# Kernel tuning notes

Measured on AMD Instinct MI355X. Metric: run time of the kernel, lower is better.

Reference implementation:

```python
"""Hybrid conditioned decoder trunk: 4 interleaved layers (FoX forgetting attention / chunked causal gMLP),
each followed by a causal depthwise-conv gated FFN; adaLN conditioning on every sub-layer; final RMSNorm.

Inputs:  x (BATCH, SEQ, D_MODEL) float32, c (BATCH, D_MODEL) float32, plus parameters.
Output:  (BATCH, SEQ, D_MODEL)
"""
import jax, jax.numpy as jnp
from jax import lax

D_MODEL = 2048
BATCH = 8
SEQ = 4096
DEPTH = 4

N_MIXERS = 2
N_A = (DEPTH + 1) // 2
N_B = DEPTH // 2
HEAD_DIM = 128
N_HEADS = D_MODEL // HEAD_DIM
Q_BLOCK = 128
CHUNK = 128
D_GM = D_MODEL
GM_GROUP = 128
N_GM_GROUPS = D_GM // GM_GROUP
D_FF = 5504
CONV_W = 3
EPS = 1e-6


def rms_norm(x, g):
    xf = x.astype(jnp.float32)
    y = xf * lax.rsqrt(jnp.mean(xf * xf, axis=-1, keepdims=True) + EPS)
    return (y * g.astype(jnp.float32)).astype(x.dtype)


def modulate(h, shift, scale):
    return h * (1 + scale[:, None, :]) + shift[:, None, :]


def fox_attention(h, w_in, b_f, w_o):
    """Forgetting attention: softmax(q k^T / sqrt(d) + F_t - F_s) v, F = cumsum(log sigmoid(forget logits))."""
    B, S, D = h.shape
    proj = h @ w_in
    q = proj[..., :D].reshape(B, S, N_HEADS, HEAD_DIM).transpose(0, 2, 1, 3)
    k = proj[..., D:2 * D].reshape(B, S, N_HEADS, HEAD_DIM).transpose(0, 2, 1, 3)
    v = proj[..., 2 * D:3 * D].reshape(B, S, N_HEADS, HEAD_DIM).transpose(0, 2, 1, 3)
    f_logit = (proj[..., 3 * D:] + b_f).astype(jnp.float32)
    log_f = jax.nn.log_sigmoid(f_logit)
    F = jnp.cumsum(log_f, axis=1).transpose(0, 2, 1)
    scale = HEAD_DIM ** -0.5
    outs = []
    for i in range(S // Q_BLOCK):
        lo, hi = i * Q_BLOCK, (i + 1) * Q_BLOCK
        qb = q[:, :, lo:hi]
        kb = k[:, :, :hi]
        vb = v[:, :, :hi]
        s = jnp.einsum('bhqd,bhkd->bhqk', qb, kb).astype(jnp.float32) * scale
        s = s + F[:, :, lo:hi, None] - F[:, :, None, :hi]
        q_pos = lo + jnp.arange(Q_BLOCK)
        k_pos = jnp.arange(hi)
        mask = k_pos[None, :] <= q_pos[:, None]
        s = jnp.where(mask, s, -jnp.inf)
        p = jax.nn.softmax(s, axis=-1).astype(v.dtype)
        outs.append(jnp.einsum('bhqk,bhkd->bhqd', p, vb))
    o = jnp.concatenate(outs, axis=2)
    o = o.transpose(0, 2, 1, 3).reshape(B, S, D)
    return o @ w_o


def chunked_gmlp(h, w_in, v_g, w_s, b_s, w_o):
    """gMLP spatial gating within 128-position chunks: u * (W_s v + b), W_s causal lower-triangular per group."""
    B, S, _ = h.shape
    z = jax.nn.gelu(h @ w_in)
    u, v = z[..., :D_GM], z[..., D_GM:]
    v = rms_norm(v, v_g)
    vc = v.reshape(B, S // CHUNK, CHUNK, N_GM_GROUPS, GM_GROUP)
    causal = jnp.tril(jnp.ones((CHUNK, CHUNK), dtype=w_s.dtype))
    w = w_s * causal[None]
    sv = jnp.einsum('gts,bnsgd->bntgd', w, vc)
    sv = sv + b_s.T[None, None, :, :, None]
    gated = u * sv.reshape(B, S, D_GM)
    return gated @ w_o


def conv_ffn(h, w_in, conv_w, conv_b, w_out):
    """Gated MLP with causal depthwise conv (width 3) between up-projection and activation."""
    a = h @ w_in
    S = a.shape[1]
    ap = jnp.pad(a, ((0, 0), (CONV_W - 1, 0), (0, 0)))
    a = (conv_w[0] * ap[:, 0:S] + conv_w[1] * ap[:, 1:S + 1]
         + conv_w[2] * ap[:, 2:S + 2] + conv_b)
    gate, up = a[..., :D_FF], a[..., D_FF:]
    return (jax.nn.silu(gate) * up) @ w_out


def setup_inputs(seed: int = 0) -> dict:
    key = jax.random.key(seed)
    ks = jax.random.split(key, 24)
    f32 = jnp.float32
    nrm = lambda k, shape, s: jax.random.normal(k, shape, f32) * s
    D = D_MODEL
    return {
        "x": nrm(ks[0], (BATCH, SEQ, D), 1.0),
        "c": nrm(ks[1], (BATCH, D), 1.0),
        "mod_w": nrm(ks[2], (DEPTH, D, 6 * D), 0.5 * D ** -0.5),
        "mod_b": nrm(ks[3], (DEPTH, 6 * D), 0.02),
        "mix_norm_g": 1.0 + nrm(ks[4], (DEPTH, D), 0.02),
        "ffn_norm_g": 1.0 + nrm(ks[5], (DEPTH, D), 0.02),
        "attn_w_in": nrm(ks[6], (N_A, D, 3 * D + N_HEADS), D ** -0.5),
        "attn_b_f": jax.random.uniform(ks[7], (N_A, N_HEADS), f32, 1.0, 6.0),
        "attn_w_o": nrm(ks[8], (N_A, D, D), D ** -0.5),
        "gm_w_in": nrm(ks[9], (N_B, D, 2 * D_GM), D ** -0.5),
        "gm_v_g": 1.0 + nrm(ks[10], (N_B, D_GM), 0.02),
        "gm_w_s": nrm(ks[11], (N_B, N_GM_GROUPS, CHUNK, CHUNK), CHUNK ** -0.5),
        "gm_b_s": 1.0 + nrm(ks[12], (N_B, N_GM_GROUPS, CHUNK), 0.1),
        "gm_w_o": nrm(ks[13], (N_B, D_GM, D), D_GM ** -0.5),
        "ffn_w_in": nrm(ks[14], (DEPTH, D, 2 * D_FF), D ** -0.5),
        "ffn_conv_w": nrm(ks[15], (DEPTH, CONV_W, 2 * D_FF), CONV_W ** -0.5),
        "ffn_conv_b": nrm(ks[16], (DEPTH, 2 * D_FF), 0.02),
        "ffn_w_out": nrm(ks[17], (DEPTH, D_FF, D), D_FF ** -0.5),
        "final_g": 1.0 + nrm(ks[18], (D,), 0.02),
    }


def reference(x, c, mod_w, mod_b, mix_norm_g, ffn_norm_g, attn_w_in, attn_b_f, attn_w_o,
              gm_w_in, gm_v_g, gm_w_s, gm_b_s, gm_w_o, ffn_w_in, ffn_conv_w, ffn_conv_b,
              ffn_w_out, final_g):
    c_act = jax.nn.silu(c)
    for i in range(DEPTH):
        mod = c_act @ mod_w[i] + mod_b[i]
        sh1, sc1, g1, sh2, sc2, g2 = jnp.split(mod, 6, axis=-1)
        h = modulate(rms_norm(x, mix_norm_g[i]), sh1, sc1)
        j = i // N_MIXERS
        if i % N_MIXERS == 0:
            y = fox_attention(h, attn_w_in[j], attn_b_f[j], attn_w_o[j])
        else:
            y = chunked_gmlp(h, gm_w_in[j], gm_v_g[j], gm_w_s[j], gm_b_s[j], gm_w_o[j])
        x = x + g1[:, None, :] * y
        h = modulate(rms_norm(x, ffn_norm_g[i]), sh2, sc2)
        x = x + g2[:, None, :] * conv_ffn(h, ffn_w_in[i], ffn_conv_w[i], ffn_conv_b[i], ffn_w_out[i])
    return rms_norm(x, final_g)
```

## Files before the change

kernel.hip:

```cpp
#include <hip/hip_runtime.h>
#include <hip/hip_bf16.h>
#include <cstdio>
#include <cstdint>
__device__ __forceinline__ int ltid() { int t = (int)threadIdx.x; asm volatile("" : "+v"(t)); return t; }
namespace pg8 {
#define PG8_LAS __attribute__((address_space(3)))
typedef unsigned short bf16_t;
typedef short bf16x8 __attribute__((ext_vector_type(8)));
typedef float f32x4 __attribute__((ext_vector_type(4)));
typedef unsigned u32x4 __attribute__((ext_vector_type(4)));
constexpr int BM = 256, BK = 64, HALF = 128, HTB = HALF * BK * 2  , STAGE_BYTES = 8 * HTB, NXCD = 8, WGM = 8;

__host__ __device__ __forceinline__ int lds_byte(int r, int c) { const int st = (r >> 4) * 2 + (c >> 5), rr = r & 15, cc = c & 31, ob = rr * 64 + cc * 2; return st * 1024 + (ob ^ (((ob >> 9) & 1) << 5)); }
__host__ __device__ __forceinline__ void stage_rc(int b, int& R, int& C) { const int st = b / 1024, sb = b % 1024, swz = sb ^ (((sb >> 9) & 1) << 5); R = (st >> 1) * 16 + swz / 64; C = (st & 1) * 32 + (swz % 64) / 2; }
__host__ __device__ __forceinline__ int perm32(int rho) { const int n = rho >> 4, i = rho & 15; return 8 * (i >> 2) + 4 * n + (i & 3); }

struct Unit { int pm, pn; };
struct Gemm { const bf16_t* A; const bf16_t* Bt; int M, N, K; };

struct StaticOrder {
    int nM, nN, nwg, G, c;
    __host__ __device__ void init(int M, int N, int G_, int c_) { nM = M / BM; nN = N / BM; nwg = nM * nN; G = G_; c = c_; }
    __host__ __device__ bool next(int i, Unit& u) const {
        const long L = (long)i * G + c; if (L >= nwg) return false;
        int wgid = (int)L; { const int q = nwg / NXCD, r = nwg % NXCD, xcd = wgid % NXCD, off = wgid / NXCD; wgid = (xcd < r ? xcd * (q + 1) : r * (q + 1) + (xcd - r) * q) + off; }
        const int nig = WGM * nN, gid = wgid / nig, fm = gid * WGM, gsz = (nM - fm) < WGM ? (nM - fm) : WGM;
        u.pm = fm + ((wgid % nig) % gsz); u.pn = (wgid % nig) / gsz; return true;
    }
    __device__ __forceinline__ void a_ready(const Unit&) const {}
    __device__ __forceinline__ void done(const Unit&) const {}
};
__device__ __forceinline__ unsigned cvt_pk_bf16(float lo, float hi) { unsigned r; asm volatile("v_cvt_pk_bf16_f32 %0, %1, %2" : "=v"(r) : "v"(lo), "v"(hi)); return r; }
typedef float f32x2 __attribute__((ext_vector_type(2)));
__device__ __forceinline__ f32x2 gelu_pk(f32x2 v) {
    const f32x2 av = __builtin_elementwise_abs(v), d = av * 0.2316418882f + 1.0f;
    f32x2 t; t.x = __builtin_amdgcn_rcpf(d.x); t.y = __builtin_amdgcn_rcpf(d.y);
    f32x2 q = t * 0.5307027145f + (-0.7265760135f); q = q * t + 0.7107068705f; q = q * t + (-0.142248368f); q = q * t + 0.127414796f; q = q * t;
    const f32x2 s = (v * v) * (-0.72134752044f);
    f32x2 e; e.x = __builtin_amdgcn_exp2f(s.x); e.y = __builtin_amdgcn_exp2f(s.y);
    const f32x2 m = v * (q * e), r = v - m;
    f32x2 o; o.x = v.x < 0.f ? m.x : r.x; o.y = v.y < 0.f ? m.y : r.y; return o;
}

__device__ __forceinline__ float gelu_tanh1(float v) {
    const float u = v * (0.7978845608f + 0.0356774081f * v * v);
    const float e = __builtin_amdgcn_exp2f(u * -2.8853900818f);
    return v * __builtin_amdgcn_rcpf(1.0f + e);
}
template <int ACT  > struct EpiStore {
    static constexpr bool PERM = true, AFTER_DRAIN = false;
    bf16_t* O; int ldc;
    __device__ __forceinline__ void operator()(const f32x4 (&acc)[2][2][4][2], const Unit& u, int wr, int wc, int fr, int fq) const {
        const int row0 = u.pm * BM + wr * 64 + fr, col0 = u.pn * BM + wc * 32 + 8 * fq;
#pragma unroll
        for (int ai = 0; ai < 2; ++ai)
#pragma unroll
            for (int m = 0; m < 4; ++m) { bf16_t* rowp = O + (size_t)(row0 + ai * HALF + m * 16) * ldc + col0;
#pragma unroll
                for (int bj = 0; bj < 2; ++bj) { f32x4 v0 = acc[ai][bj][m][0], v1 = acc[ai][bj][m][1];
                    if (ACT == 1) {
#pragma unroll
                        for (int j = 0; j < 4; ++j) { v0[j] = gelu_tanh1(v0[j]); v1[j] = gelu_tanh1(v1[j]); } }
                    u32x4 w; w.x = cvt_pk_bf16(v0[0], v0[1]); w.y = cvt_pk_bf16(v0[2], v0[3]); w.z = cvt_pk_bf16(v1[0], v1[1]); w.w = cvt_pk_bf16(v1[2], v1[3]);
                    *(u32x4*)(rowp + bj * HALF) = w; } }
    }
};
struct EpiQKV {
    static constexpr bool PERM = true, AFTER_DRAIN = false;
    bf16_t* QKV; size_t tstride; float qscale;
    __device__ __forceinline__ void operator()(const f32x4 (&acc)[2][2][4][2], const Unit& u, int wr, int wc, int fr, int fq) const {
        const int tok0 = u.pm * BM, b = tok0 >> 12, s0 = (tok0 & 4095) + wr * 64 + fr;
        const int colt = u.pn * BM, t = colt >> 11, hd0 = (colt & 2047) >> 7;
        bf16_t* base = QKV + (size_t)t * tstride; const float sc = t == 0 ? qscale : 1.0f;
#pragma unroll
        for (int bj = 0; bj < 2; ++bj) { bf16_t* hb = base + ((size_t)(b * 16 + hd0 + bj) * 4096 + s0) * 128 + wc * 32 + 8 * fq;
#pragma unroll
            for (int ai = 0; ai < 2; ++ai)
#pragma unroll
                for (int m = 0; m < 4; ++m) { const f32x4 v0 = acc[ai][bj][m][0] * sc, v1 = acc[ai][bj][m][1] * sc;
                    u32x4 w; w.x = cvt_pk_bf16(v0[0], v0[1]); w.y = cvt_pk_bf16(v0[2], v0[3]); w.z = cvt_pk_bf16(v1[0], v1[1]); w.w = cvt_pk_bf16(v1[2], v1[3]);
                    *(u32x4*)(hb + (size_t)(ai * HALF + m * 16) * 128) = w; } }
    }
};
struct EpiRes {
    static constexpr bool PERM = false, AFTER_DRAIN = false;
    const float* xin; float* xout; const float* gate; int gpitch;
    __device__ __forceinline__ void operator()(const f32x4 (&acc)[2][2][4][2], const Unit& u, int wr, int wc, int fr, int fq) const {
        const int row0 = u.pm * BM + wr * 64 + fr, col0 = u.pn * BM + wc * 32 + 4 * fq, b = (u.pm * BM) >> 12;
        f32x4 gv[2][2];
#pragma unroll
        for (int bj = 0; bj < 2; ++bj)
#pragma unroll
            for (int n = 0; n < 2; ++n) gv[bj][n] = *(const f32x4*)(gate + (size_t)b * gpitch + col0 + bj * HALF + n * 16);
#pragma unroll
        for (int ai = 0; ai < 2; ++ai)
#pragma unroll
            for (int m = 0; m < 4; ++m) { const size_t off = (size_t)(row0 + ai * HALF + m * 16) * 2048 + col0;
#pragma unroll
                for (int bj = 0; bj < 2; ++bj)
#pragma unroll
                    for (int n = 0; n < 2; ++n) { const f32x4 xo = *(const f32x4*)(xin + off + bj * HALF + n * 16);
                        *(f32x4*)(xout + off + bj * HALF + n * 16) = xo + gv[bj][n] * acc[ai][bj][m][n]; }
                asm volatile("" ::: "memory"); }
    }
};
__device__ __forceinline__ int f2i(float v) { return __builtin_bit_cast(int, v); }
__device__ __forceinline__ float i2f(int v) { return __builtin_bit_cast(float, v); }
template <int SH> __device__ __forceinline__ float dpp_ror(float v) { return i2f(__builtin_amdgcn_update_dpp(0, f2i(v), 0x120 + SH, 0xf, 0xf, true)); }
template <int SH> __device__ __forceinline__ float dpp_shr_fill(float fill, float cur) { return i2f(__builtin_amdgcn_update_dpp(f2i(fill), f2i(cur), 0x110 + SH, 0xf, 0xf, false)); }
struct EpiConv {
    static constexpr bool PERM = true, AFTER_DRAIN = false;
    bf16_t* ACT; const float* cw; const float* cb; float* HALO; PG8_LAS float* X;
    __device__ __forceinline__ void operator()(f32x4 (&acc)[2][2][4][2], const Unit& u, int wr, int wc, int fr, int fq) const {
        const int tcol = wc * 32 + 8 * fq, ch0 = u.pn * 128 + tcol;
#if defined(MK_KREP) && MK_KREP > 1
#pragma unroll
        for (int ai = 0; ai < 2; ++ai)
#pragma unroll
            for (int bj = 0; bj < 2; ++bj)
#pragma unroll
                for (int m = 0; m < 4; ++m)
#pragma unroll
                    for (int n = 0; n < 2; ++n) acc[ai][bj][m][n] *= (1.0f / MK_KREP);
#endif
        if (fr >= 14) {
#pragma unroll
            for (int ai = 0; ai < 2; ++ai)
#pragma unroll
                for (int bj = 0; bj < 2; ++bj)
#pragma unroll
                    for (int n = 0; n < 2; ++n) *(PG8_LAS f32x4*)(X + (((ai * 2 + wr) * 2 + (fr - 14)) * 256) + bj * 128 + tcol + 4 * n) = acc[ai][bj][3][n];
            if (wr == 1) {
#pragma unroll
                for (int bj = 0; bj < 2; ++bj)
#pragma unroll
                    for (int n = 0; n < 2; ++n) *(f32x4*)(HALO + ((size_t)u.pm * 4 + 2 + (fr - 14)) * 11008 + bj * 5504 + ch0 + 4 * n) = acc[1][bj][3][n]; }
        }
        if (fr < 2 && wr == 0) {
#pragma unroll
            for (int bj = 0; bj < 2; ++bj)
#pragma unroll
                for (int n = 0; n < 2; ++n) *(f32x4*)(HALO + ((size_t)u.pm * 4 + fr) * 11008 + bj * 5504 + ch0 + 4 * n) = acc[0][bj][0][n]; }
        asm volatile("s_waitcnt lgkmcnt(0)" ::: "memory"); __builtin_amdgcn_s_barrier(); asm volatile("" ::: "memory");
#pragma unroll
        for (int bj = 0; bj < 2; ++bj) {
            f32x4 w0[2], w1[2], w2[2], bb[2];
#pragma unroll
            for (int n = 0; n < 2; ++n) { const float* p = cw + bj * 5504 + ch0 + 4 * n; w0[n] = *(const f32x4*)p; w1[n] = *(const f32x4*)(p + 11008); w2[n] = *(const f32x4*)(p + 2 * 11008); bb[n] = *(const f32x4*)(cb + bj * 5504 + ch0 + 4 * n); }
            __builtin_amdgcn_sched_barrier(0);
#pragma unroll
            for (int ai = 0; ai < 2; ++ai) { const int g = ai * 2 + wr;
#pragma unroll
                for (int n = 0; n < 2; ++n) {
                    f32x4 h1 = (f32x4){0.f, 0.f, 0.f, 0.f}, h2 = h1;
                    if (g > 0) { h1 = *(const PG8_LAS f32x4*)(X + (((g - 1) * 2 + 1) * 256) + bj * 128 + tcol + 4 * n); h2 = *(const PG8_LAS f32x4*)(X + (((g - 1) * 2 + (fr & 1)) * 256) + bj * 128 + tcol + 4 * n); }
#pragma unroll
                    for (int m = 3; m >= 0; --m) { const f32x4 x = acc[ai][bj][m][n]; f32x4 r;
#pragma unroll
                        for (int e = 0; e < 4; ++e) { float f1, f2;
                            if (m > 0) { const float xp = acc[ai][bj][m - 1][n][e]; f1 = dpp_ror<1>(xp); f2 = dpp_ror<2>(xp); } else { f1 = h1[e]; f2 = h2[e]; }
                            const float p1 = dpp_shr_fill<1>(f1, x[e]), p2 = dpp_shr_fill<2>(f2, x[e]);
                            r[e] = bb[n][e] + w2[n][e] * x[e] + w1[n][e] * p1 + w0[n][e] * p2; }
                        asm volatile("" : "+v"(r));
                        acc[ai][bj][m][n] = r; }
                    __builtin_amdgcn_sched_barrier(0); } }
        }
        const int row0 = u.pm * BM + wr * 64 + fr;
#pragma unroll
        for (int ai = 0; ai < 2; ++ai)
#pragma unroll
            for (int m = 0; m < 4; ++m) { f32x4 o[2];
#pragma unroll
                for (int n = 0; n < 2; ++n)
#pragma unroll
                    for (int e = 0; e < 4; ++e) { const float gt = acc[ai][0][m][n][e]; o[n][e] = gt * __builtin_amdgcn_rcpf(1.0f + __builtin_amdgcn_exp2f(gt * -1.4426950408889634f)) * acc[ai][1][m][n][e]; }
                u32x4 w; w.x = cvt_pk_bf16(o[0][0], o[0][1]); w.y = cvt_pk_bf16(o[0][2], o[0][3]); w.z = cvt_pk_bf16(o[1][0], o[1][1]); w.w = cvt_pk_bf16(o[1][2], o[1][3]);
                *(u32x4*)(ACT + (size_t)(row0 + ai * HALF + m * 16) * 5504 + ch0) = w; }
    }
};
template <class Epi, class Sched, bool ALIGN_EPI = false, bool SP2 = false, int KREP = 1>
__device__ __forceinline__ void gemm_phase(PG8_LAS unsigned char* lds, const Gemm g, const Sched& S, const Epi& E) {
    const int tid = ltid(), wid = __builtin_amdgcn_readfirstlane(tid >> 6), lane = tid & 63, wr = wid >> 2, wc = wid & 3, fr = lane & 15, fq = lane >> 4;
    const int K = g.K, nt = K / BK;
    unsigned voffA[2], voffB[2];
#pragma unroll
    for (int i = 0; i < 2; ++i) { int R, C; stage_rc(tid * 16 + i * 8192, R, C); const int Rb = Epi::PERM ? ((R & ~31) + perm32(R & 31)) : R;
        voffA[i] = (unsigned)(R * K + C) * 2u; voffB[i] = (unsigned)(Rb * K + C) * 2u; }
    const size_t kstep = (size_t)(BK * 2);
    const size_t hstep = (size_t)HALF * K * 2;
    const size_t tstep = 2 * hstep;
    const unsigned ldsw = (unsigned)wid * 1024u;
    const int aoff = lds_byte(wr * 64 + fr, fq * 8), boff = lds_byte(wc * 32 + fr, fq * 8);
#define PG8_SA(b, h) (((b) * 2 + (h)) * HTB)
#define PG8_SB(b, h) ((4 + (b) * 2 + (h)) * HTB)
#define PG8_STAGE(bufoff, gbase, voff) do { _Pragma("unroll") for (int _i = 0; _i < 2; ++_i) \
        __builtin_amdgcn_global_load_lds((const unsigned*)((const char*)(gbase) + (voff)[_i]), (PG8_LAS unsigned*)(lds + (bufoff) + ldsw + _i * 8192), 16, 0, 0); } while (0)
#define PG8_LDA(dst, b, h) do { _Pragma("unroll") for (int m = 0; m < 4; ++m) _Pragma("unroll") for (int k = 0; k < 2; ++k) dst[m][k] = *(const PG8_LAS bf16x8*)(lds + PG8_SA(b, h) + aoff + m * 2048 + k * 1024); } while (0)
#define PG8_LDB(dst, b, h) do { _Pragma("unroll") for (int n = 0; n < 2; ++n) _Pragma("unroll") for (int k = 0; k < 2; ++k) dst[n][k] = *(const PG8_LAS bf16x8*)(lds + PG8_SB(b, h) + boff + n * 2048 + k * 1024); } while (0)
#define PG8_MMA(ai, bj, At, Bt) do { __builtin_amdgcn_s_setprio(1); _Pragma("unroll") for (int m = 0; m < 4; ++m) _Pragma("unroll") for (int n = 0; n < 2; ++n) _Pragma("unroll") for (int k = 0; k < 2; ++k) \
        acc[ai][bj][m][n] = __builtin_amdgcn_mfma_f32_16x16x32_bf16(Bt[n][k], At[m][k], acc[ai][bj][m][n], 0, 0, 0); __builtin_amdgcn_s_setprio(0); } while (0)
#define PG8_WAIT_V(n) asm volatile("s_waitcnt vmcnt(" #n ")" ::: "memory")
#define PG8_WAIT_L(n) asm volatile("s_waitcnt lgkmcnt(" #n ")" ::: "memory")
#define PG8_BAR __builtin_amdgcn_s_barrier()
#define PG8_SCHED __builtin_amdgcn_sched_barrier(0)
    Unit cur, nxt; int ui = 0;
    if (!S.next(0, cur)) return;
    f32x4 acc[2][2][4][2];
#pragma unroll
    for (int a = 0; a < 2; ++a)
#pragma unroll
        for (int b = 0; b < 2; ++b)
#pragma unroll
            for (int m = 0; m < 4; ++m)
#pragma unroll
                for (int n = 0; n < 2; ++n) acc[a][b][m][n] = (f32x4){0.f, 0.f, 0.f, 0.f};
    bf16x8 At[4][2], B0[2][2], B1[2][2];
    const char* cA = (const char*)g.A + (size_t)cur.pm * tstep; const char* cB = (const char*)g.Bt + (size_t)cur.pn * tstep;
    S.a_ready(cur);
    if constexpr (SP2) {
        PG8_STAGE(PG8_SB(0, 0), cB, voffB); PG8_STAGE(PG8_SB(0, 1), cB + hstep, voffB); PG8_STAGE(PG8_SA(0, 0), cA, voffA); PG8_STAGE(PG8_SA(0, 1), cA + hstep, voffA);
        if (wr == 1) PG8_BAR;
        PG8_WAIT_V(2); PG8_BAR;
        PG8_STAGE(PG8_SB(1, 0), cB + kstep, voffB); PG8_STAGE(PG8_SA(1, 0), cA + kstep, voffA); PG8_STAGE(PG8_SB(1, 1), cB + hstep + kstep, voffB);
        PG8_WAIT_V(6); PG8_BAR;
    } else {
        PG8_STAGE(PG8_SB(0, 0), cB, voffB); PG8_STAGE(PG8_SA(0, 0), cA, voffA); PG8_STAGE(PG8_SB(0, 1), cB + hstep, voffB); PG8_STAGE(PG8_SA(0, 1), cA + hstep, voffA);
        if (wr == 1) PG8_BAR;
        PG8_WAIT_V(4); PG8_BAR;
        PG8_STAGE(PG8_SB(1, 0), cB + kstep, voffB); PG8_STAGE(PG8_SA(1, 0), cA + kstep, voffA); PG8_STAGE(PG8_SB(1, 1), cB + hstep + kstep, voffB);
        PG8_WAIT_V(6); PG8_BAR;
    }
    for (;;) {
        const bool has_next = S.next(ui + 1, nxt);
        const char* nA = has_next ? (const char*)g.A + (size_t)nxt.pm * tstep : cA; const char* nB = has_next ? (const char*)g.Bt + (size_t)nxt.pn * tstep : cB;
        for (int t = 0; t < nt * KREP; t += 2) {
            const bool last = (t == nt * KREP - 2);
            const int t1w = KREP > 1 ? ((t + 1) & (nt - 1)) : t + 1, t2w = KREP > 1 ? ((t + 2) & (nt - 1)) : t + 2;
            const char* a1 = cA + (size_t)t1w * kstep;
            const char* a2 = last ? nA : cA + (size_t)t2w * kstep; const char* b2 = last ? nB : cB + (size_t)t2w * kstep;
            const char* a3 = a2 + kstep; const char* b3 = b2 + kstep;
            if (last && has_next) S.a_ready(nxt);
            if constexpr (SP2) {
            PG8_LDB(B0, 0, 0); PG8_LDB(B1, 0, 1); PG8_SCHED; PG8_LDA(At, 0, 0); PG8_STAGE(PG8_SA(1, 1), a1 + hstep, voffA);
            PG8_WAIT_V(8); PG8_WAIT_L(0); PG8_BAR; PG8_MMA(0, 0, At, B0); PG8_MMA(0, 1, At, B1); PG8_BAR; PG8_SCHED;
            PG8_LDA(At, 0, 1); PG8_STAGE(PG8_SB(0, 0), b2, voffB); PG8_STAGE(PG8_SB(0, 1), b2 + hstep, voffB); PG8_STAGE(PG8_SA(0, 0), a2, voffA);
            PG8_WAIT_V(8); PG8_WAIT_L(0); PG8_BAR; PG8_MMA(1, 0, At, B0); PG8_MMA(1, 1, At, B1); PG8_BAR; PG8_SCHED;
            PG8_LDB(B0, 1, 0); PG8_LDB(B1, 1, 1); PG8_SCHED; PG8_LDA(At, 1, 0); PG8_STAGE(PG8_SA(0, 1), a2 + hstep, voffA);
            PG8_WAIT_V(8); PG8_WAIT_L(0); PG8_BAR; PG8_MMA(0, 0, At, B0); PG8_MMA(0, 1, At, B1); PG8_BAR; PG8_SCHED;
            PG8_LDA(At, 1, 1); PG8_STAGE(PG8_SB(1, 0), b3, voffB); PG8_STAGE(PG8_SB(1, 1), b3 + hstep, voffB); PG8_STAGE(PG8_SA(1, 0), a3, voffA);
            PG8_WAIT_V(8); PG8_WAIT_L(0); PG8_BAR; PG8_MMA(1, 0, At, B0); PG8_MMA(1, 1, At, B1); PG8_BAR; PG8_SCHED;
            } else {
            PG8_LDB(B0, 0, 0); PG8_SCHED; PG8_LDA(At, 0, 0); PG8_STAGE(PG8_SA(1, 1), a1 + hstep, voffA);
            PG8_WAIT_L(8); PG8_BAR; PG8_WAIT_L(0); PG8_MMA(0, 0, At, B0); PG8_BAR; PG8_SCHED;
            PG8_LDB(B1, 0, 1); PG8_STAGE(PG8_SB(0, 0), b2, voffB);
            PG8_BAR; PG8_WAIT_L(0); PG8_MMA(0, 1, At, B1); PG8_BAR;
            PG8_LDA(At, 0, 1); PG8_STAGE(PG8_SA(0, 0), a2, voffA);
            PG8_BAR; PG8_WAIT_L(0); PG8_MMA(1, 0, At, B0); PG8_BAR; PG8_SCHED;
            PG8_STAGE(PG8_SB(0, 1), b2 + hstep, voffB);
            PG8_WAIT_V(6); PG8_BAR; PG8_MMA(1, 1, At, B1); PG8_BAR;
            PG8_LDB(B0, 1, 0); PG8_SCHED; PG8_LDA(At, 1, 0); PG8_STAGE(PG8_SA(0, 1), a2 + hstep, voffA);
            PG8_WAIT_L(8); PG8_BAR; PG8_WAIT_L(0); PG8_MMA(0, 0, At, B0); PG8_BAR; PG8_SCHED;
            PG8_LDB(B1, 1, 1); PG8_STAGE(PG8_SB(1, 0), b3, voffB);
            PG8_BAR; PG8_WAIT_L(0); PG8_MMA(0, 1, At, B1); PG8_BAR;
            PG8_LDA(At, 1, 1); PG8_STAGE(PG8_SA(1, 0), a3, voffA);
            PG8_BAR; PG8_WAIT_L(0); PG8_MMA(1, 0, At, B0); PG8_BAR; PG8_SCHED;
            PG8_STAGE(PG8_SB(1, 1), b3 + hstep, voffB);
            PG8_WAIT_V(6); PG8_BAR; PG8_MMA(1, 1, At, B1); PG8_BAR;
            }
        }
        if constexpr (ALIGN_EPI) { if (wr == 0) PG8_BAR; }
        if constexpr (!Epi::AFTER_DRAIN) { E(acc, cur, wr, wc, fr, fq); S.done(cur); }
        if (!has_next) break;
#pragma unroll
        for (int a = 0; a < 2; ++a)
#pragma unroll
            for (int b = 0; b < 2; ++b)
#pragma unroll
                for (int m = 0; m < 4; ++m)
#pragma unroll
                    for (int n = 0; n < 2; ++n) acc[a][b][m][n] = (f32x4){0.f, 0.f, 0.f, 0.f};
        cur = nxt; cA = nA; cB = nB; ++ui;
        if constexpr (ALIGN_EPI) { if (wr == 1) PG8_BAR; }
    }
    PG8_WAIT_V(0);
    if constexpr (!ALIGN_EPI) { if (wr == 0) PG8_BAR; }
    PG8_BAR;
    if constexpr (Epi::AFTER_DRAIN) { E.fused(acc, cur, wr, wc, fr, fq, lds, wid, lane); S.done(cur); }
#undef PG8_SA
#undef PG8_SB
#undef PG8_STAGE
#undef PG8_LDA
#undef PG8_LDB
#undef PG8_MMA
#undef PG8_WAIT_V
#undef PG8_WAIT_L
#undef PG8_BAR
#undef PG8_SCHED
}
}
namespace fox {
enum { ORDER_NATURAL = 0, ORDER_REVERSED = 1, ORDER_PAIRED = 2, ORDER_XCD = 4 };
constexpr int B = 8, H = 16, HKV = 16, SQ = 4096, SKV = 4096, D = 128;
constexpr int QOFF = 0;
constexpr int WINDOW = SKV;
constexpr float THR = 8.f;
constexpr bool WSKIP = false;
constexpr float SCALE = 0.08838834764831845f;
constexpr float QSCALE = SCALE * 1.4426950408889634f;
constexpr int NW = 8, QBLK = 32, KVBLK = 64, QB = NW * QBLK;
constexpr int SHM_V = KVBLK * D * 2, SHM_K = KVBLK * D * 2;
constexpr int LDS_FB = 2 * SHM_V + 2 * SHM_K + NW * 64 * 4;
constexpr int LDS_BYTES = LDS_FB + SKV * 4;
constexpr int OPITCH = H * D;
using bf16 = __hip_bfloat16;
typedef short bf16x8 __attribute__((ext_vector_type(8)));
typedef short s16x4 __attribute__((ext_vector_type(4)));
typedef float f32x16 __attribute__((ext_vector_type(16)));
typedef float f32x4 __attribute__((ext_vector_type(4)));
typedef unsigned u32x4 __attribute__((ext_vector_type(4)));
template <class A, class Bt> struct same_t { static constexpr bool v = false; };
template <class A> struct same_t<A, A> { static constexpr bool v = true; };

#define KSWZ(row, colB) ((row) * 256 + ((colB) ^ (((row) & 7) << 4)))
#define SBAR() __builtin_amdgcn_sched_barrier(0)
__device__ __forceinline__ int v_st(int k, int c) { const int kk = (k & ~0xC) | ((k & 4) << 1) | ((k & 8) >> 1); return ((kk >> 3) * 4 + (c >> 5)) * 512 + ((kk & 7) * 32 + (c & 31)) * 2; }
__device__ __forceinline__ int v_rd_base(int lane) { return ((lane & 3) << 3) | (((lane >> 2) & 3) << 6) | (((lane >> 4) & 1) << 5) | (((lane >> 5) & 1) << 8); }
constexpr int v_rd_off(int d0, int ks, int half) { return d0 * 512 + ks * 4096 + half * 2048; }
__device__ __forceinline__ int crow(int r, int hi) { return (r & 3) + 8 * (r >> 2) + 4 * hi; }
__device__ __forceinline__ unsigned cvtpk(float lo, float hi) {
    unsigned r; asm volatile("v_cvt_pk_bf16_f32 %0, %1, %2" : "=v"(r) : "v"(lo), "v"(hi)); return r;
}
__device__ __forceinline__ bf16x8 pack8(f32x4 a, f32x4 b) {
    u32x4 w = {cvtpk(a[0], a[1]), cvtpk(a[2], a[3]), cvtpk(b[0], b[1]), cvtpk(b[2], b[3])};
    return *reinterpret_cast<bf16x8*>(&w);
}
template <class T> __device__ __forceinline__ bf16x8 load8(const T* p) {
    if constexpr (same_t<T, float>::v) { return pack8(*(const f32x4*)p, *(const f32x4*)(p + 4)); }
    else { return *reinterpret_cast<const bf16x8*>(p); }
}
__device__ __forceinline__ void mask_tile(f32x16& p0, f32x16& p1, int dq, unsigned W) {
    const float NEG = -__builtin_inff();
#pragma unroll
    for (int r = 0; r < 16; ++r) {
        const int c = (r & 3) + 8 * (r >> 2);
        if ((unsigned)(dq - c) >= W) p0[r] = NEG;
        if ((unsigned)(dq - c - 32) >= W) p1[r] = NEG;
    }
}
__device__ __forceinline__ void partialSM(f32x16& p0, f32x16& p1, float& m_reg, float& mn, float& alpha) {
    float pmax = p0[0]; for (int r = 1; r < 16; ++r) pmax = fmaxf(pmax, p0[r]); for (int r = 0; r < 16; ++r) pmax = fmaxf(pmax, p1[r]);
    { auto rr = __builtin_amdgcn_permlane32_swap(__float_as_uint(pmax), __float_as_uint(pmax), false, false);
      pmax = fmaxf(__uint_as_float(rr[0]), __uint_as_float(rr[1])); }
    constexpr float THR2 = THR * 1.4426950408889634f;
    if (__builtin_expect(__all((pmax - m_reg) <= THR2), 1)) { mn = m_reg; alpha = 1.f; }
    else { mn = fmaxf(m_reg, pmax); alpha = __builtin_amdgcn_exp2f(m_reg - mn); m_reg = mn; }
    for (int r = 0; r < 16; ++r) p0[r] = p0[r] - mn; for (int r = 0; r < 16; ++r) p1[r] = p1[r] - mn;
    for (int r = 0; r < 16; ++r) p0[r] = __builtin_amdgcn_exp2f(p0[r]);
}
__device__ __forceinline__ void finishSM(f32x16& p0, f32x16& p1, float alpha, float& l_reg, bf16x8& pa0, bf16x8& pa1, bf16x8& pa2, bf16x8& pa3) {
    for (int r = 0; r < 16; ++r) p1[r] = __builtin_amdgcn_exp2f(p1[r]);
    float ps = 0; for (int r = 0; r < 16; ++r) ps += p0[r]; for (int r = 0; r < 16; ++r) ps += p1[r];
    { auto rr = __builtin_amdgcn_permlane32_swap(__float_as_uint(ps), __float_as_uint(ps), false, false);
      ps = __uint_as_float(rr[0]) + __uint_as_float(rr[1]); }
    l_reg = l_reg * alpha + ps;
#define PK4(P, B_, OUT) do { unsigned a0 = cvtpk(P[B_+0], P[B_+1]), a1 = cvtpk(P[B_+2], P[B_+3]);                          \
        unsigned b0 = cvtpk(P[B_+4], P[B_+5]), b1 = cvtpk(P[B_+6], P[B_+7]);                                             \
        auto r0 = __builtin_amdgcn_permlane32_swap(a0, b0, false, false); auto r1 = __builtin_amdgcn_permlane32_swap(a1, b1, false, false); \
        u32x4 w = {r0[0], r1[0], r0[1], r1[1]}; OUT = *reinterpret_cast<bf16x8*>(&w); } while (0)
    PK4(p0, 0, pa0); PK4(p0, 8, pa1); PK4(p1, 0, pa2); PK4(p1, 8, pa3);
#undef PK4
}
template <int KB, bool SK>
__device__ __forceinline__ void qkt(f32x16& p0, f32x16& p1, const char* K_lds, int r32, int hi, const bf16x8* qr, bool act, const char* fb) {
    if (SK && !act) { const float NEG = -__builtin_inff();
#pragma unroll
        for (int r = 0; r < 16; ++r) { p0[r] = NEG; p1[r] = NEG; } return; }
#pragma unroll
    for (int q = 0; q < 4; ++q) { const f32x4 b0 = *reinterpret_cast<const f32x4*>(fb + q * 32), b1 = *reinterpret_cast<const f32x4*>(fb + 128 + q * 32);
#pragma unroll
        for (int i = 0; i < 4; ++i) { p0[4 * q + i] = b0[i]; p1[4 * q + i] = b1[i]; } }
    const char* kb[4];
#pragma unroll
    for (int dd = 0; dd < 4; ++dd) kb[dd] = K_lds + KB * SHM_K + KSWZ(r32, (dd * 16 + hi * 8) * 2);
#pragma unroll
    for (int d0 = 0; d0 < 8; ++d0) { const char* a = kb[d0 & 3] + (d0 >> 2) * 128;
        bf16x8 b0 = *reinterpret_cast<const bf16x8*>(a);
        bf16x8 b1 = *reinterpret_cast<const bf16x8*>(a + 32 * 256);
        p0 = __builtin_amdgcn_mfma_f32_32x32x16_bf16(b0, qr[d0], p0, 0, 0, 0);
        p1 = __builtin_amdgcn_mfma_f32_32x32x16_bf16(b1, qr[d0], p1, 0, 0, 0); }
}
template <int VB, bool SK>
__device__ __forceinline__ void pv_tile(f32x16* o, int vb0, bf16x8 pa0, bf16x8 pa1, bf16x8 pa2, bf16x8 pa3, bool act) {
    if (SK && !act) return;
#define TRRD(dst, off) asm volatile("ds_read_b64_tr_b16 %0, %1 offset:%2" : "=&v"(dst) : "v"(vb0), "i"(off) : "memory")
#define PV_D0(d0) do { s16x4 l0, l1, l2, l3, h0, h1, h2, h3; constexpr int b_ = VB * SHM_V + v_rd_off(d0, 0, 0);     \
        TRRD(l0, b_); TRRD(h0, b_ + 2048); TRRD(l1, b_ + 4096); TRRD(h1, b_ + 6144); TRRD(l2, b_ + 8192); TRRD(h2, b_ + 10240); TRRD(l3, b_ + 12288); TRRD(h3, b_ + 14336); \
        asm volatile("s_waitcnt lgkmcnt(0)" ::: "memory"); SBAR();                 \
        o[d0] = __builtin_amdgcn_mfma_f32_32x32x16_bf16(pa0, (bf16x8){l0[0], l0[1], l0[2], l0[3], h0[0], h0[1], h0[2], h0[3]}, o[d0], 0, 0, 0);   \
        o[d0] = __builtin_amdgcn_mfma_f32_32x32x16_bf16(pa1, (bf16x8){l1[0], l1[1], l1[2], l1[3], h1[0], h1[1], h1[2], h1[3]}, o[d0], 0, 0, 0);   \
        o[d0] = __builtin_amdgcn_mfma_f32_32x32x16_bf16(pa2, (bf16x8){l2[0], l2[1], l2[2], l2[3], h2[0], h2[1], h2[2], h2[3]}, o[d0], 0, 0, 0);   \
        o[d0] = __builtin_amdgcn_mfma_f32_32x32x16_bf16(pa3, (bf16x8){l3[0], l3[1], l3[2], l3[3], h3[0], h3[1], h3[2], h3[3]}, o[d0], 0, 0, 0); } while (0)
    PV_D0(0); PV_D0(1); PV_D0(2); PV_D0(3);
#undef PV_D0
#undef TRRD
}
template <class TIn, class TOut> struct BlockRef { const TIn* Q; const TIn* K; const TIn* V; TOut* O; const float* FB; int P0; };
template <class TIn> struct Seam {
    bf16x8 qr[8];
    bf16x8 st_v0, st_v1, st_k0, st_k1; f32x4 sf0, sf1, sf2, sf3;
    f32x4 tq[16];
};
__device__ __forceinline__ int swa_jlo(int P0, int W) { const int lowk = P0 - W + 1; return lowk > 0 ? lowk / KVBLK : 0; }
#define ROW(p, k0, rr) ((p) + (size_t)((k0) + (rr)) * D + sc)
#define VMW() asm volatile("s_waitcnt vmcnt(0)" ::: "memory")
#define VMWN(n) asm volatile("s_waitcnt vmcnt(%0)" :: "i"(n) : "memory")
#define SLOAD_H(Kp, Vp, k0) do { S.st_v0 = load8<TIn>(ROW(Vp, k0, sr)); S.st_v1 = load8<TIn>(ROW(Vp, k0, 32 + sr));              \
                         S.st_k0 = load8<TIn>(ROW(Kp, k0, sr)); S.st_k1 = load8<TIn>(ROW(Kp, k0, 32 + sr)); } while (0)
#define SWRITE_HK(bf) do { *(bf16x8*)(K_lds + (bf) * SHM_K + kws) = S.st_k0; *(bf16x8*)(K_lds + (bf) * SHM_K + kws + 32 * 256) = S.st_k1; } while (0)
#define SWRITE_HV(bf) do { *(bf16x8*)(V_lds + (bf) * SHM_V + vst0) = S.st_v0; *(bf16x8*)(V_lds + (bf) * SHM_V + vst1) = S.st_v1; } while (0)
#define SWRITE_H(bf) do { SWRITE_HV(bf); SWRITE_HK(bf); } while (0)
#define SLOAD_F(p, k0) do { S.sf0 = *(const f32x4*)ROW(p, k0, sr); S.sf1 = *(const f32x4*)(ROW(p, k0, sr) + 4);                \
                            S.sf2 = *(const f32x4*)ROW(p, k0, 32 + sr); S.sf3 = *(const f32x4*)(ROW(p, k0, 32 + sr) + 4); } while (0)
#define SWRITE_KF(bf) do { *(bf16x8*)(K_lds + (bf) * SHM_K + kws) = pack8(S.sf0, S.sf1); *(bf16x8*)(K_lds + (bf) * SHM_K + kws + 32 * 256) = pack8(S.sf2, S.sf3); } while (0)
#define SWRITE_VF(bf) do { *(bf16x8*)(V_lds + (bf) * SHM_V + vst0) = pack8(S.sf0, S.sf1); *(bf16x8*)(V_lds + (bf) * SHM_V + vst1) = pack8(S.sf2, S.sf3); } while (0)
template <class TIn, class TOut>
__device__ __forceinline__ void causal_swa_prime(const BlockRef<TIn, TOut>& cur, int W, char* lds, Seam<TIn>& S) {
    constexpr bool F32 = same_t<TIn, float>::v;
    const int tid = ltid(), wid = __builtin_amdgcn_readfirstlane(tid >> 6), lane = tid & 63, r32 = lane & 31, hi = lane >> 5;
    const int sr = tid >> 4, sc = (tid & 15) * 8, kws = KSWZ(sr, sc * 2); char* K_lds = lds + 2 * SHM_V;
    const int kb0 = swa_jlo(cur.P0, W) * KVBLK;
    for (int d0 = 0; d0 < 8; ++d0) S.qr[d0] = load8<TIn>(cur.Q + (size_t)(wid * QBLK + r32) * D + d0 * 16 + hi * 8);
    if constexpr (F32) { SLOAD_F((const float*)cur.K, kb0); VMW(); SWRITE_KF(0); SBAR(); SLOAD_F((const float*)cur.V, kb0); }
    else { SLOAD_H(cur.K, cur.V, kb0); VMW(); SWRITE_HK(0); }
    __syncthreads();
}
template <class TIn, class TOut>
__device__ __forceinline__ void causal_swa_block(const BlockRef<TIn, TOut>& cur, const BlockRef<TIn, TOut>& nxt, int skv, int W, char* lds, Seam<TIn>& S) {
    constexpr bool F32 = same_t<TIn, float>::v;
    const int tid = ltid(), wid = __builtin_amdgcn_readfirstlane(tid >> 6), lane = tid & 63, r32 = lane & 31, hi = lane >> 5;
    const int j_lo = swa_jlo(cur.P0, W);
    int j_hi = (cur.P0 + QB - 1) / KVBLK + 1; if (j_hi > skv / KVBLK) j_hi = skv / KVBLK;
    const int NT = j_hi - j_lo;
    const int kbn = swa_jlo(nxt.P0, W) * KVBLK;
    const int qlo = cur.P0 + wid * QBLK, qm = qlo + r32 - 4 * hi;
    char* V_lds = lds; char* K_lds = lds + 2 * SHM_V;
    float* ws = (float*)(lds + 2 * SHM_V + 2 * SHM_K) + wid * 64; float* li_l = ws, * al_l = ws + 32;
    float m_reg = -1e30f, l_reg = 0; f32x16 o[4] = {};
    float* fbuf = (float*)(lds + LDS_FB);
    { const int nk = cur.P0 + QB;
      for (int i4 = tid * 4; i4 < nk; i4 += 64 * NW * 4) *(f32x4*)(fbuf + i4) = *(const f32x4*)(cur.FB + i4);
      __syncthreads(); }
    const char* fbl = (const char*)fbuf + hi * 16;
    const int sr = tid >> 4, sc = (tid & 15) * 8, vst0 = v_st(sr, sc), vst1 = v_st(32 + sr, sc), kws = KSWZ(sr, sc * 2);
    const int vb0 = (int)(uintptr_t)V_lds + v_rd_base(lane);
    const TIn* Kh = cur.K; const TIn* Vh = cur.V;
#define RESC(a) do { if (__any((a) < 1.f)) { if (hi == 0) al_l[r32] = (a); asm volatile("s_waitcnt lgkmcnt(0)" ::: "memory");              \
                     for (int d_ = 0; d_ < 4; ++d_) for (int r = 0; r < 16; ++r) o[d_][r] *= al_l[crow(r, hi)]; } } while (0)
#define KBASE(t) ((j_lo + (t)) * KVBLK)
#define ACT(t) (KBASE(t) <= qlo + QBLK - 1 && KBASE(t) + KVBLK - 1 >= qlo - W + 1)
#define MASKT(P0_, P1_, t) do { const int kb_ = KBASE(t); if ((!SK || ACT(t)) && (kb_ + KVBLK - 1 > qlo || kb_ <= qlo + QBLK - 1 - W)) mask_tile(P0_, P1_, qm - kb_, (unsigned)W); } while (0)
    constexpr int NQL = F32 ? 16 : 8;
    constexpr bool SK = WSKIP && !F32;
#define SEAM_K0() do { VMWN(NQL); if constexpr (F32) { SWRITE_KF(0); SBAR(); SLOAD_F((const float*)nxt.V, kbn); } else { SWRITE_HK(0); } SBAR(); } while (0)
    f32x16 pA0, pA1, pB0, pB1; float mnA, mnB, alA, alB; bf16x8 pa0, pa1, pa2, pa3;
    if constexpr (F32) { VMW(); SWRITE_VF(0); SBAR(); } else { SWRITE_HV(0); SBAR(); }
    if (NT > 1) { if constexpr (F32) SLOAD_F((const float*)Kh, KBASE(1)); else SLOAD_H(Kh, Vh, KBASE(1)); }
    SBAR(); qkt<0, SK>(pA0, pA1, K_lds, r32, hi, S.qr, ACT(0), fbl + KBASE(0) * 4);
    if constexpr (F32) { if (NT > 1) { VMW(); SWRITE_KF(1); SBAR(); SLOAD_F((const float*)Vh, KBASE(1)); } }
    MASKT(pA0, pA1, 0); partialSM(pA0, pA1, m_reg, mnA, alA);
    if (NT > 1) { VMW(); if constexpr (F32) { SWRITE_VF(1); SBAR(); if (NT > 2) SLOAD_F((const float*)Kh, KBASE(2)); } else SWRITE_H(1); }
    __syncthreads();
#define HALF_STEP(PX0, PX1, mnX, alX, PY0, PY1, alY, t, KB, VB, SB) do {                                                      \
        SBAR(); qkt<KB, SK>(PX0, PX1, K_lds, r32, hi, S.qr, ACT(t), fbl + KBASE(t) * 4);                                             \
        finishSM(PY0, PY1, alY, l_reg, pa0, pa1, pa2, pa3); SBAR();                                                           \
        if ((t) + 1 < NT) { if constexpr (F32) { VMW(); SWRITE_KF(SB); SBAR(); SLOAD_F((const float*)Vh, KBASE((t) + 1)); }  \
                            else { SLOAD_H(Kh, Vh, KBASE((t) + 1)); } SBAR(); }                                               \
        pv_tile<VB, SK>(o, vb0, pa0, pa1, pa2, pa3, ACT((t) - 1)); MASKT(PX0, PX1, (t)); partialSM(PX0, PX1, m_reg, mnX, alX);                                        \
        __syncthreads();                                                                                                      \
        if ((t) + 1 < NT) { VMW(); if constexpr (F32) { SWRITE_VF(SB); SBAR(); if ((t) + 2 < NT) SLOAD_F((const float*)Kh, KBASE((t) + 2)); } \
                            else { SWRITE_H(SB); } }                                                                          \
        RESC(alX); __syncthreads(); } while (0)
    for (int t = 1; t + 1 < NT; t += 2) {
        HALF_STEP(pB0, pB1, mnB, alB, pA0, pA1, alA, t, 1, 0, 0);
        HALF_STEP(pA0, pA1, mnA, alA, pB0, pB1, alB, t + 1, 0, 1, 1);
    }
    const bool even = (NT & 1) == 0;
    if (even) { SBAR(); qkt<1, SK>(pB0, pB1, K_lds, r32, hi, S.qr, ACT(NT - 1), fbl + KBASE(NT - 1) * 4); SBAR(); }
#define QROW(e) (nxt.Q + (size_t)(wid * QBLK + r32) * D + ((e) >> 1) * 16 + hi * 8 + ((e) & 1) * 4)
    if constexpr (F32) { SLOAD_F((const float*)nxt.K, kbn); SBAR();
#pragma unroll
        for (int e = 0; e < 8; ++e) S.tq[e] = *(const f32x4*)QROW(e); }
    else { SLOAD_H(nxt.K, nxt.V, kbn); SBAR();
#pragma unroll
        for (int d0 = 0; d0 < 8; ++d0) S.qr[d0] = load8<TIn>(nxt.Q + (size_t)(wid * QBLK + r32) * D + d0 * 16 + hi * 8); }
    SBAR();
    finishSM(pA0, pA1, alA, l_reg, pa0, pa1, pa2, pa3); SBAR();
    if constexpr (F32) {
#pragma unroll
        for (int e = 8; e < 16; ++e) S.tq[e] = *(const f32x4*)QROW(e); SBAR(); }
#undef QROW
    pv_tile<0, SK>(o, vb0, pa0, pa1, pa2, pa3, ACT(even ? NT - 2 : NT - 1));
    if (even) { MASKT(pB0, pB1, NT - 1); partialSM(pB0, pB1, m_reg, mnB, alB); __syncthreads(); RESC(alB);
        finishSM(pB0, pB1, alB, l_reg, pa0, pa1, pa2, pa3); SBAR(); pv_tile<1, SK>(o, vb0, pa0, pa1, pa2, pa3, ACT(NT - 1)); }
    SBAR(); SEAM_K0();
    if (hi == 0) li_l[r32] = l_reg; asm volatile("s_waitcnt lgkmcnt(0)" ::: "memory");
    float rli[16];
#pragma unroll
    for (int r = 0; r < 16; ++r) rli[r] = __builtin_amdgcn_rcpf(li_l[crow(r, hi)]);
    TOut* Ow = cur.O + (size_t)(wid * QBLK) * OPITCH;
#pragma unroll
    for (int r = 0; r < 16; ++r) { const int orow = crow(r, hi);
#pragma unroll
        for (int d0 = 0; d0 < 4; ++d0) { const float v = o[d0][r] * rli[r];
            if constexpr (same_t<TOut, float>::v) { Ow[(size_t)orow * OPITCH + d0 * 32 + r32] = v; }
            else { const float vn = __shfl_xor(v, 1);
                   if ((r32 & 1) == 0) *(unsigned*)(Ow + (size_t)orow * OPITCH + d0 * 32 + r32) = cvtpk(v, vn); } } }
    if constexpr (F32) {
#pragma unroll
        for (int d0 = 0; d0 < 8; ++d0) S.qr[d0] = pack8(S.tq[2 * d0], S.tq[2 * d0 + 1]); }
    __syncthreads();
#undef RESC
#undef KBASE
#undef ACT
#undef MASKT
#undef SEAM_K0
#undef HALF_STEP
}
#undef ROW
#undef VMW
#undef VMWN
#undef SLOAD_H
#undef SWRITE_HK
#undef SWRITE_HV
#undef SWRITE_H
#undef SLOAD_F
#undef SWRITE_KF
#undef SWRITE_VF
constexpr int NQB = SQ / QB, NXI = NQB / 2, NITEMS = NXI * B * H;
struct SwaItem { int bh, qb0, qb1; };
__device__ __forceinline__ SwaItem swa_decode(int L) { SwaItem it; it.bh = L / NXI; const int x = L - it.bh * NXI; it.qb0 = x; it.qb1 = NQB - 1 - x; return it; }
template <class TIn, class TOut>
__device__ __forceinline__ BlockRef<TIn, TOut> swa_ref(const SwaItem& it, int pass, const TIn* Q, const TIn* K, const TIn* V, TOut* O, const float* FB) {
    const int qb = pass ? it.qb1 : it.qb0;
    BlockRef<TIn, TOut> r;
    r.Q = Q + ((size_t)it.bh * SQ + (size_t)qb * QB) * D;
    r.O = O + ((size_t)(it.bh / H) * SQ + (size_t)qb * QB) * OPITCH + (it.bh % H) * D;
    r.K = K + (size_t)it.bh * SKV * D; r.V = V + (size_t)it.bh * SKV * D; r.FB = FB + (size_t)it.bh * SKV; r.P0 = qb * QB;
    return r;
}
__device__ __forceinline__ void att_phase(char* lds, const bf16* Q, const bf16* K, const bf16* V, bf16* O, const float* FB, int wg, int nwg) {
    int L = wg; if (L >= NITEMS) return;
    SwaItem it = swa_decode(L); int pass = 0;
    BlockRef<bf16, bf16> cur = swa_ref<bf16, bf16>(it, 0, Q, K, V, O, FB);
    Seam<bf16> S;
    causal_swa_prime<bf16, bf16>(cur, WINDOW, lds, S);
    for (;;) {
        const bool more_pass = pass == 0 && it.qb1 != it.qb0, more_item = L + nwg < NITEMS, last = !more_pass && !more_item;
        SwaItem itn = it; int passn = pass + 1, Ln = L;
        if (!more_pass) { passn = 0; Ln = more_item ? L + nwg : L; itn = swa_decode(Ln); }
        const BlockRef<bf16, bf16> nxt = last ? cur : swa_ref<bf16, bf16>(itn, passn, Q, K, V, O, FB);
        causal_swa_block<bf16, bf16>(cur, nxt, SKV, WINDOW, lds, S);
        if (last) break;
        cur = nxt; it = itn; pass = passn; L = Ln;
    }
}
}
constexpr int DM = 2048, NBATCH = 8, SEQ = 4096, DEPTH = 4, NHEAD = 16, HDIM = 128, DFF = 5504, NFF2 = 2 * DFF, MTOK = NBATCH * SEQ;
constexpr int NQKVF = 3 * DM + NHEAD;
constexpr float EPS = 1e-6f;
constexpr int NWAVES = 8;
#ifndef MK_PER_PHASE
#define MK_PER_PHASE 0
#endif
constexpr size_t MiB = 1u << 20;
constexpr size_t WS_CTL = 0, CTL_ZERO_BYTES = 1 * MiB;
constexpr size_t WS_MOD = 1 * MiB;
constexpr size_t WS_LOGF = 3 * MiB;
constexpr size_t WS_FB = 5 * MiB;
constexpr size_t WS_VRSTD = 7 * MiB;
constexpr size_t WS_WF = 7 * MiB + 512 * 1024;
constexpr size_t WS_WQKV = 8 * MiB;
constexpr size_t WS_WO = 56 * MiB;
constexpr size_t WS_WGI = 72 * MiB;
constexpr size_t WS_WGO = 104 * MiB;
constexpr size_t WS_WF1 = 120 * MiB;
constexpr size_t WS_WF2 = 292 * MiB;
constexpr size_t WS_H = 378 * MiB;
constexpr size_t WS_R = 506 * MiB;
constexpr size_t WS_END = WS_R + 384 * MiB;
constexpr int CW_TMO = 0, CW_BAR = 4096;

constexpr int RING_OFF = 0, RING_BYTES = 131072, XCH_OFF = 131072;
constexpr int LDSCTL_OFF = 143360, MISC_OFF = LDSCTL_OFF + 320;
constexpr int LDS_BYTES = 147456;

#define GAS __attribute__((address_space(1)))
#define LAS __attribute__((address_space(3)))
typedef unsigned short bf16;
typedef unsigned v4u __attribute__((ext_vector_type(4)));
typedef unsigned v2u __attribute__((ext_vector_type(2)));
typedef float f32x4 __attribute__((ext_vector_type(4)));
typedef short bf16x8 __attribute__((ext_vector_type(8)));
typedef GAS unsigned gu32;
#define RLX_AGENT __ATOMIC_RELAXED, __HIP_MEMORY_SCOPE_AGENT
#define LDS_WAIT() asm volatile("s_waitcnt lgkmcnt(0)" ::: "memory")
#define VM_WAIT() asm volatile("s_waitcnt vmcnt(0)" ::: "memory")
__device__ __forceinline__ unsigned f2bf(float f) { unsigned u = __builtin_bit_cast(unsigned, f); return (u + 0x7fffu + ((u >> 16) & 1u)) >> 16; }
__device__ __forceinline__ unsigned pk2(float lo, float hi) { return f2bf(lo) | (f2bf(hi) << 16); }
__device__ __forceinline__ float bf2f(unsigned short b) { return __builtin_bit_cast(float, (unsigned)b << 16); }
__device__ __forceinline__ float bflo(unsigned w) { return __builtin_bit_cast(float, w << 16); }
__device__ __forceinline__ float bfhi(unsigned w) { return __builtin_bit_cast(float, w & 0xffff0000u); }
#define XB_TMO      128
#define XB_XCNT(j)  (256  + 64 * (j))
#define XB_XSUB(j)  (1280 + 64 * (j))
#define XB_XGEN(j)  (2304 + 64 * (j))
#define XB_TOP      3328
#define XB_TOPGEN   3392
#define XCD_BAR_WORDS 3456
#define XB_SPIN_CAP (1u << 18)

__device__ __forceinline__ unsigned xb_ld(unsigned* p)              { return __hip_atomic_load((GAS unsigned*)p, __ATOMIC_RELAXED, __HIP_MEMORY_SCOPE_AGENT); }
__device__ __forceinline__ unsigned xb_add(unsigned* p, unsigned v) { return __hip_atomic_fetch_add((GAS unsigned*)p, v, __ATOMIC_RELAXED, __HIP_MEMORY_SCOPE_AGENT); }
__device__ __forceinline__ unsigned xb_xcc_id() { return (unsigned)__builtin_amdgcn_s_getreg((3 << 11) | 20) & 0xFu; }
#define XB_SPIN(cond, bar) do { unsigned _sp = 0; while (cond) { __builtin_amdgcn_s_sleep(1); \
    if ((++_sp & 255u) == 0u) { if (xb_ld(&(bar)[XB_TMO])) break; if (_sp > XB_SPIN_CAP) { xb_add(&(bar)[XB_TMO], 1u); break; } } } } while (0)

struct XcdBarrier {
    unsigned* bar; unsigned x;
    volatile LAS unsigned* st;
};

__device__ __forceinline__ XcdBarrier xcd_barrier_post(unsigned* bar, volatile LAS unsigned* st) {
    XcdBarrier b; b.bar = bar; b.x = xb_xcc_id(); b.st = st;
    if (threadIdx.x == 0) (void)xb_add(&bar[XB_XCNT(b.x)], 1u);
    return b;
}
__device__ __forceinline__ void xcd_barrier_complete(unsigned* bar, unsigned x, unsigned& nloc, unsigned& nx) {
    const unsigned G = gridDim.x * gridDim.y * gridDim.z;
    unsigned sum, cnt, mine, sp = 0u;
    for (;;) {
        sum = 0u; cnt = 0u; mine = 0u;
#pragma unroll
        for (unsigned j = 0; j < 16; ++j) { const unsigned c = xb_ld(&bar[XB_XCNT(j)]); sum += c; cnt += (c > 0u) ? 1u : 0u; mine = (j == x) ? c : mine; }
        if (sum == G) break;
        __builtin_amdgcn_s_sleep(1);
        if ((++sp & 255u) == 0u) { if (xb_ld(&bar[XB_TMO])) break; if (sp > XB_SPIN_CAP) { xb_add(&bar[XB_TMO], 1u); break; } }
    }
    nloc = mine > 0u ? mine : 1u; nx = cnt > 0u ? cnt : 1u;
}

__device__ __forceinline__ void xcd_barrier(const XcdBarrier& b) {
    asm volatile("s_waitcnt vmcnt(0)" ::: "memory");
    __syncthreads();
    if (threadIdx.x == 0) {
        unsigned* bar = b.bar;
        __builtin_amdgcn_s_waitcnt(0);
        unsigned nloc = b.st[0], nx = b.st[1];
        if (nloc == 0u) { xcd_barrier_complete(bar, b.x, nloc, nx); b.st[0] = nloc; b.st[1] = nx; }
        const unsigned old = xb_add(&bar[XB_XSUB(b.x)], 1u);
        const unsigned gen = old / nloc;
        if (old + 1u == (gen + 1u) * nloc) {
            __builtin_amdgcn_fence(__ATOMIC_RELEASE, "agent");
            asm volatile("s_waitcnt vmcnt(0)" ::: "memory");
            const unsigned og = xb_add(&bar[XB_TOP], 1u);
            const unsigned tg = og / nx;
            if (og + 1u == (tg + 1u) * nx) xb_add(&bar[XB_TOPGEN], 1u);
            else XB_SPIN(xb_ld(&bar[XB_TOPGEN]) == tg, bar);
            __builtin_amdgcn_fence(__ATOMIC_ACQUIRE, "agent");
            xb_add(&bar[XB_XGEN(b.x)], 1u);
            asm volatile("s_waitcnt vmcnt(0)" ::: "memory");
        } else {
            XB_SPIN(xb_ld(&bar[XB_XGEN(b.x)]) == gen, bar);
            __builtin_amdgcn_fence(__ATOMIC_ACQUIRE, "agent");
            asm volatile("s_waitcnt vmcnt(0)" ::: "memory");
        }
    }
    __syncthreads();
}
struct Frame {
    LAS unsigned char* lds; char* ldsg;
    volatile LAS unsigned* MISC;
    int tid, lane, wave, vcu, G, bid;
    const GAS float* const __attribute__((address_space(4)))* inp;
    GAS float* outg; GAS unsigned char* wsg;
    __device__ __forceinline__ const float* in(int i) const { return (const float*)inp[i]; }
};
enum { IN_X = 0, IN_C, IN_MODW, IN_MODB, IN_MIXG, IN_FFNG, IN_AWIN, IN_ABF, IN_AWO, IN_GWIN, IN_GVG, IN_GWS, IN_GBS, IN_GWO, IN_FWIN, IN_FCW, IN_FCB, IN_FWOUT, IN_FING };
enum { MW_BID = 16, MW_G, MW_VCU, MW_INP, MW_INP_HI, MW_WS, MW_WS_HI, MW_OUT, MW_OUT_HI };
__device__ __forceinline__ unsigned misc_rd(const Frame& F, int k) { return (unsigned)__builtin_amdgcn_readfirstlane((int)F.MISC[k]); }
__device__ __forceinline__ bool relaunder(Frame& F) {
    int t = (int)threadIdx.x; asm volatile("" : "+v"(t)); F.tid = t; F.lane = t & 63; F.wave = __builtin_amdgcn_readfirstlane(t >> 6);
    F.bid = (int)misc_rd(F, MW_BID); F.G = (int)misc_rd(F, MW_G); F.vcu = (int)misc_rd(F, MW_VCU);
    F.inp = (const GAS float* const __attribute__((address_space(4)))*)(((unsigned long long)misc_rd(F, MW_INP_HI) << 32) | misc_rd(F, MW_INP));
    F.wsg = (GAS unsigned char*)(((unsigned long long)misc_rd(F, MW_WS_HI) << 32) | misc_rd(F, MW_WS));
    F.outg = (GAS float*)(((unsigned long long)misc_rd(F, MW_OUT_HI) << 32) | misc_rd(F, MW_OUT));
    return true; }
__device__ __forceinline__ float wave_sum(float v) {
#pragma unroll
    for (int o = 1; o < 64; o <<= 1) v += __shfl_xor(v, o);
    return v;
}
__device__ __forceinline__ void transpose_item(const float* W, int ldw, int K, bf16* WT, int k0, int n0, int dst_row0, int ncols, LAS float* scr, int lane) {
    const int nl = lane & 31;
#pragma unroll 8
    for (int i = 0; i < 32; ++i) { const int kk = 2 * i + (lane >> 5); if (nl < ncols) scr[kk * 33 + nl] = W[(size_t)(k0 + kk) * ldw + n0 + nl]; }
    LDS_WAIT(); asm volatile("" ::: "memory");
    const int c = lane & 7;
#pragma unroll
    for (int j = 0; j < 4; ++j) { const int n = (lane >> 3) + 8 * j; const LAS float* s = scr + (8 * c) * 33 + n;
        if (n < ncols) { v4u o; o.x = pk2(s[0 * 33], s[1 * 33]); o.y = pk2(s[2 * 33], s[3 * 33]); o.z = pk2(s[4 * 33], s[5 * 33]); o.w = pk2(s[6 * 33], s[7 * 33]);
            *(GAS v4u*)(WT + (size_t)(dst_row0 + n) * K + k0 + 8 * c) = o; } }
    LDS_WAIT(); asm volatile("" ::: "memory");
}
__device__ __forceinline__ void pro_phase(Frame& F) {
    __syncthreads();
    {
        LAS float* cact = (LAS float*)(F.lds + RING_OFF);
        LAS float* red = (LAS float*)(F.lds + RING_OFF + 65536);
        float* mod = (float*)((unsigned char*)F.wsg + WS_MOD);
        for (int item = F.bid; item < 192; item += F.G) {
            for (int idx = F.tid; idx < NBATCH * DM; idx += NWAVES * 64) { const int b = idx >> 11, k = idx & 2047; const float v = F.in(IN_C)[idx]; cact[k * 8 + b] = v / (1.0f + __expf(-v)); }
            __syncthreads();
            const int i = item / 48, nbase = (item % 48) * 256;
            const float* wp = F.in(IN_MODW) + ((size_t)i * DM + F.wave * 256) * 12288 + nbase + F.lane * 4;
            f32x4 acc[8];
#pragma unroll
            for (int b = 0; b < 8; ++b) acc[b] = (f32x4){0.f, 0.f, 0.f, 0.f};
#pragma unroll 8
            for (int kk = 0; kk < 256; ++kk) {
                const f32x4 w = *(const GAS f32x4*)(wp + (size_t)kk * 12288);
                const LAS f32x4* cp = (const LAS f32x4*)(cact + (F.wave * 256 + kk) * 8);
                const f32x4 c0 = cp[0], c1 = cp[1];
                acc[0] += w * c0.x; acc[1] += w * c0.y; acc[2] += w * c0.z; acc[3] += w * c0.w;
                acc[4] += w * c1.x; acc[5] += w * c1.y; acc[6] += w * c1.z; acc[7] += w * c1.w;
            }
#pragma unroll
            for (int b = 0; b < 8; ++b) *(LAS f32x4*)(red + (F.wave * 8 + b) * 256 + F.lane * 4) = acc[b];
            __syncthreads();
            for (int o = F.tid; o < 2048; o += NWAVES * 64) { const int b = o >> 8, col = o & 255; float s = 0.f;
#pragma unroll
                for (int w = 0; w < 8; ++w) s += red[(w * 8 + b) * 256 + col];
                mod[((size_t)i * 8 + b) * 12288 + nbase + col] = s + F.in(IN_MODB)[i * 12288 + nbase + col]; }
            __syncthreads();
        }
    }
    LAS float* scr = (LAS float*)(F.lds + RING_OFF + F.wave * 16384);
    const int gw = F.vcu * NWAVES + F.wave, NGW = F.G * NWAVES;
    constexpr int I_QKV = 32 * 192, I_F = 32, I_O = 32 * 64, I_GI = 32 * 128, I_GO = 32 * 64, I_F1 = 32 * 344, I_F2 = 86 * 64;
    constexpr int NITEMS = 2 * (I_QKV + I_F + I_O + I_GI + I_GO) + 4 * (I_F1 + I_F2);
    bf16* Wqkv = (bf16*)((unsigned char*)F.wsg + WS_WQKV); bf16* Wf = (bf16*)((unsigned char*)F.wsg + WS_WF); bf16* Wo = (bf16*)((unsigned char*)F.wsg + WS_WO); bf16* Wgi = (bf16*)((unsigned char*)F.wsg + WS_WGI);
    bf16* Wgo = (bf16*)((unsigned char*)F.wsg + WS_WGO); bf16* Wf1 = (bf16*)((unsigned char*)F.wsg + WS_WF1); bf16* Wf2 = (bf16*)((unsigned char*)F.wsg + WS_WF2);
    for (int it = gw; it < NITEMS; it += NGW) {
        int r = it;
        if (r < 2 * I_QKV) { const int j = r / I_QKV, q = r % I_QKV, kb = q / 192, nb = q % 192;
            transpose_item(F.in(IN_AWIN) + (size_t)j * DM * NQKVF, NQKVF, DM, Wqkv + (size_t)j * 6144 * DM, 64 * kb, 32 * nb, 32 * nb, 32, scr, F.lane); continue; } r -= 2 * I_QKV;
        if (r < 2 * I_F) { const int j = r / I_F, kb = r % I_F;
            transpose_item(F.in(IN_AWIN) + (size_t)j * DM * NQKVF, NQKVF, DM, Wf + (size_t)j * 16 * DM, 64 * kb, 6144, 0, 16, scr, F.lane); continue; } r -= 2 * I_F;
        if (r < 2 * I_O) { const int j = r / I_O, q = r % I_O, kb = q / 64, nb = q % 64;
            transpose_item(F.in(IN_AWO) + (size_t)j * DM * DM, DM, DM, Wo + (size_t)j * DM * DM, 64 * kb, 32 * nb, 32 * nb, 32, scr, F.lane); continue; } r -= 2 * I_O;
        if (r < 2 * I_GI) { const int j = r / I_GI, q = r % I_GI, kb = q / 128, nb = q % 128;
            transpose_item(F.in(IN_GWIN) + (size_t)j * DM * 4096, 4096, DM, Wgi + (size_t)j * 4096 * DM, 64 * kb, 32 * nb, 32 * nb, 32, scr, F.lane); continue; } r -= 2 * I_GI;
        if (r < 2 * I_GO) { const int j = r / I_GO, q = r % I_GO, kb = q / 64, nb = q % 64;
            transpose_item(F.in(IN_GWO) + (size_t)j * DM * DM, DM, DM, Wgo + (size_t)j * DM * DM, 64 * kb, 32 * nb, 32 * nb, 32, scr, F.lane); continue; } r -= 2 * I_GO;
        if (r < 4 * I_F1) { const int j = r / I_F1, q = r % I_F1, kb = q / 344, nb = q % 344;
            const int n0 = 32 * nb, isup = n0 >= DFF, cch = n0 - isup * DFF;
            transpose_item(F.in(IN_FWIN) + (size_t)j * DM * NFF2, NFF2, DM, Wf1 + (size_t)j * NFF2 * DM, 64 * kb, n0, 256 * (cch >> 7) + 128 * isup + (cch & 127), 32, scr, F.lane); continue; } r -= 4 * I_F1;
        { const int j = r / I_F2, q = r % I_F2, kb = q / 64, nb = q % 64;
            transpose_item(F.in(IN_FWOUT) + (size_t)j * DFF * DM, DM, DFF, Wf2 + (size_t)j * DM * DFF, 64 * kb, 32 * nb, 32 * nb, 32, scr, F.lane); }
    }
}
__device__ __forceinline__ void norm_phase(Frame& F, const float* xin, const float* g, const float* shift, const float* scale, bf16* H) {
    const int gw = F.vcu * NWAVES + F.wave, NGW = F.G * NWAVES;
    for (int rb = gw; rb < MTOK / 16; rb += NGW) {
        const int b = (rb * 16) >> 12;
        f32x4 gs[8], sh[8];
#pragma unroll
        for (int j = 0; j < 8; ++j) { const int c4 = F.lane + 64 * j;
            gs[j] = ((const GAS f32x4*)g)[c4] * (((const GAS f32x4*)(scale + (size_t)b * 12288))[c4] + 1.0f); sh[j] = ((const GAS f32x4*)(shift + (size_t)b * 12288))[c4]; }
        for (int r = 0; r < 16; ++r) { const size_t row = (size_t)rb * 16 + r;
            const GAS f32x4* xr = (const GAS f32x4*)(xin + row * DM) + F.lane;
            f32x4 v[8]; float ss = 0.f;
#pragma unroll
            for (int j = 0; j < 8; ++j) { v[j] = xr[64 * j]; ss += (v[j].x * v[j].x + v[j].y * v[j].y) + (v[j].z * v[j].z + v[j].w * v[j].w); }
            const float rstd = 1.0f / sqrtf(wave_sum(ss) * (1.0f / DM) + EPS);
            GAS v2u* o8 = (GAS v2u*)(H + row * DM) + F.lane;
#pragma unroll
            for (int j = 0; j < 8; ++j) { const f32x4 o = v[j] * rstd * gs[j] + sh[j]; v2u w; w.x = pk2(o.x, o.y); w.y = pk2(o.z, o.w); o8[64 * j] = w; } }
    }
}
__device__ __forceinline__ void normf_phase(Frame& F, float* x, const float* g) {
    const int gw = F.vcu * NWAVES + F.wave, NGW = F.G * NWAVES;
    for (int rb = gw; rb < MTOK / 16; rb += NGW) {
        f32x4 gs[8];
#pragma unroll
        for (int j = 0; j < 8; ++j) gs[j] = ((const GAS f32x4*)g)[F.lane + 64 * j];
        for (int r = 0; r < 16; ++r) { const size_t row = (size_t)rb * 16 + r;
            GAS f32x4* xr = (GAS f32x4*)(x + row * DM) + F.lane;
            f32x4 v[8]; float ss = 0.f;
#pragma unroll
            for (int j = 0; j < 8; ++j) { v[j] = xr[64 * j]; ss += (v[j].x * v[j].x + v[j].y * v[j].y) + (v[j].z * v[j].z + v[j].w * v[j].w); }
            const float rstd = 1.0f / sqrtf(wave_sum(ss) * (1.0f / DM) + EPS);
#pragma unroll
            for (int j = 0; j < 8; ++j) xr[64 * j] = v[j] * rstd * gs[j]; }
    }
}
__device__ __forceinline__ void fg_phase(Frame& F, const bf16* H, const bf16* Wf, const float* bfv, float* LOGF) {
    const int gw = F.vcu * NWAVES + F.wave, NGW = F.G * NWAVES, fr = F.lane & 15, fq = F.lane >> 4;
    for (int rb = gw; rb < MTOK / 16; rb += NGW) {
        const GAS bf16x8* ap = (const GAS bf16x8*)(H + ((size_t)rb * 16 + fr) * DM + fq * 8);
        const GAS bf16x8* bp = (const GAS bf16x8*)(Wf + (size_t)fr * DM + fq * 8);
        f32x4 acc = (f32x4){0.f, 0.f, 0.f, 0.f};
#pragma unroll 8
        for (int ks = 0; ks < 64; ++ks) acc = __builtin_amdgcn_mfma_f32_16x16x32_bf16(bp[ks * 4], ap[ks * 4], acc, 0, 0, 0);
        const f32x4 bb = *(const GAS f32x4*)(bfv + 4 * fq); f32x4 o;
#pragma unroll
        for (int i = 0; i < 4; ++i) { const float z = acc[i] + bb[i]; o[i] = fminf(z, 0.f) - log1pf(__expf(-fabsf(z))); }
        *(GAS f32x4*)(LOGF + ((size_t)rb * 16 + fr) * 16 + 4 * fq) = o;
    }
}
__device__ __forceinline__ void cum_phase(Frame& F, const float* LOGF, float* FB) {
    const int gw = F.vcu * NWAVES + F.wave, NGW = F.G * NWAVES;
    for (int bh = gw; bh < NBATCH * NHEAD; bh += NGW) { const int b = bh >> 4, h = bh & 15;
        const float* p = LOGF + ((size_t)b * SEQ + F.lane * 64) * 16 + h;
        float v[64]; float s = 0.f;
#pragma unroll
        for (int i = 0; i < 64; ++i) { s += p[i * 16]; v[i] = s; }
        float incl = s;
#pragma unroll
        for (int o = 1; o < 64; o <<= 1) { const float t = __shfl_up(incl, o); if (F.lane >= o) incl += t; }
        const float excl = incl - s;
        GAS f32x4* q = (GAS f32x4*)(FB + (size_t)bh * SEQ + F.lane * 64);
#pragma unroll
        for (int i = 0; i < 16; ++i) q[i] = (f32x4){-(excl + v[4 * i]) * 1.4426950408889634f, -(excl + v[4 * i + 1]) * 1.4426950408889634f, -(excl + v[4 * i + 2]) * 1.4426950408889634f, -(excl + v[4 * i + 3]) * 1.4426950408889634f};
    }
}
__device__ __forceinline__ void vstat_phase(Frame& F, const bf16* Z, float* VRSTD) {
    const int gw = F.vcu * NWAVES + F.wave, NGW = F.G * NWAVES;
    for (int rb = gw; rb < MTOK / 16; rb += NGW)
        for (int r = 0; r < 16; ++r) { const size_t row = (size_t)rb * 16 + r;
            const GAS v4u* vp = (const GAS v4u*)(Z + row * 4096 + 2048) + F.lane; float ss = 0.f;
#pragma unroll
            for (int j = 0; j < 4; ++j) { const v4u w = vp[64 * j];
#pragma unroll
                for (int e = 0; e < 4; ++e) { const float a = bflo(w[e]), c = bfhi(w[e]); ss += a * a + c * c; } }
            const float rstd = 1.0f / sqrtf(wave_sum(ss) * (1.0f / DM) + EPS);
            if (F.lane == 0) VRSTD[row] = rstd; }
}
template <int VB>
__device__ __forceinline__ void gate_pv(fox::f32x16* o, int vb0, fox::bf16x8 pa0, fox::bf16x8 pa1, fox::bf16x8 pa2, fox::bf16x8 pa3) {
    using fox::s16x4; using fox::bf16x8;
#define TRRD(dst, off) asm volatile("ds_read_b64_tr_b16 %0, %1 offset:%2" : "=&v"(dst) : "v"(vb0), "i"(off) : "memory")
#define PV_D0(d0) do { s16x4 l0, l1, l2, l3, h0, h1, h2, h3; constexpr int b_ = VB * fox::SHM_V + fox::v_rd_off(d0, 0, 0); \
        TRRD(l0, b_); TRRD(h0, b_ + 2048); TRRD(l1, b_ + 4096); TRRD(h1, b_ + 6144); TRRD(l2, b_ + 8192); TRRD(h2, b_ + 10240); TRRD(l3, b_ + 12288); TRRD(h3, b_ + 14336); \
        asm volatile("s_waitcnt lgkmcnt(0)" ::: "memory"); __builtin_amdgcn_sched_barrier(0); \
        o[d0] = __builtin_amdgcn_mfma_f32_32x32x16_bf16((bf16x8){l0[0], l0[1], l0[2], l0[3], h0[0], h0[1], h0[2], h0[3]}, pa0, o[d0], 0, 0, 0);   \
        o[d0] = __builtin_amdgcn_mfma_f32_32x32x16_bf16((bf16x8){l1[0], l1[1], l1[2], l1[3], h1[0], h1[1], h1[2], h1[3]}, pa1, o[d0], 0, 0, 0);   \
        o[d0] = __builtin_amdgcn_mfma_f32_32x32x16_bf16((bf16x8){l2[0], l2[1], l2[2], l2[3], h2[0], h2[1], h2[2], h2[3]}, pa2, o[d0], 0, 0, 0);   \
        o[d0] = __builtin_amdgcn_mfma_f32_32x32x16_bf16((bf16x8){l3[0], l3[1], l3[2], l3[3], h3[0], h3[1], h3[2], h3[3]}, pa3, o[d0], 0, 0, 0); } while (0)
    PV_D0(0); PV_D0(1); PV_D0(2); PV_D0(3);
#undef PV_D0
#undef TRRD
}
__device__ __forceinline__ void gate_phase(Frame& F, const bf16* Z, const float* VRSTD, const float* vg, const float* Ws, const float* bs, bf16* GT) {
    using fox::bf16x8; using fox::f32x16;
    const int r32 = F.lane & 31, hi = F.lane >> 5, c = F.wave >> 2, t0 = 32 * (F.wave & 3);
    const int vb0 = (int)(uintptr_t)(F.ldsg + RING_OFF) + c * 32768 + fox::v_rd_base(F.lane);
    bf16x8 aw[8]; int gcur = -1;
    for (int item = F.bid; item < (MTOK / 256) * 16; item += F.G) {
        const int g = item & 15, pnl = item >> 4; const size_t row0 = (size_t)pnl * 256;
        if (g != gcur) { gcur = g;
            const float* wr_ = Ws + ((size_t)g * 128 + t0 + r32) * 128 + 8 * hi;
#pragma unroll
            for (int ks = 0; ks < 8; ++ks) { const f32x4 a = *(const GAS f32x4*)(wr_ + 16 * ks), b = *(const GAS f32x4*)(wr_ + 16 * ks + 4); const int s0 = 16 * ks + 8 * hi; int t = t0 + r32; asm volatile("" : "+v"(t));
                v4u w; w.x = pk2(s0 + 0 <= t ? a.x : 0.f, s0 + 1 <= t ? a.y : 0.f); w.y = pk2(s0 + 2 <= t ? a.z : 0.f, s0 + 3 <= t ? a.w : 0.f);
                       w.z = pk2(s0 + 4 <= t ? b.x : 0.f, s0 + 5 <= t ? b.y : 0.f); w.w = pk2(s0 + 6 <= t ? b.z : 0.f, s0 + 7 <= t ? b.w : 0.f);
                aw[ks] = __builtin_bit_cast(bf16x8, w); } }
#pragma unroll 2
        for (int ps = 0; ps < 8; ++ps) { const int idx = ps * (NWAVES * 64) + F.tid, row = idx >> 4, c8 = (idx & 15) * 8, s = row & 127;
            const v4u w = *(const GAS v4u*)(Z + (row0 + row) * 4096 + 2048 + g * 128 + c8); const float rs = VRSTD[row0 + row];
            const f32x4 g0 = *(const GAS f32x4*)(vg + g * 128 + c8), g1 = *(const GAS f32x4*)(vg + g * 128 + c8 + 4);
            v4u o; o.x = pk2(bflo(w.x) * rs * g0.x, bfhi(w.x) * rs * g0.y); o.y = pk2(bflo(w.y) * rs * g0.z, bfhi(w.y) * rs * g0.w);
                   o.z = pk2(bflo(w.z) * rs * g1.x, bfhi(w.z) * rs * g1.y); o.w = pk2(bflo(w.w) * rs * g1.z, bfhi(w.w) * rs * g1.w);
            *(LAS v4u*)(F.lds + RING_OFF + ((row >> 7) * 2 + (s >> 6)) * 16384 + fox::v_st(s & 63, c8)) = o; }
        __syncthreads();
        f32x16 o[4] = {};
        gate_pv<0>(o, vb0, aw[0], aw[1], aw[2], aw[3]);
        if (t0 >= 64) gate_pv<1>(o, vb0, aw[4], aw[5], aw[6], aw[7]);
        { const size_t grow = row0 + c * 128 + t0 + r32; const float bias = bs[g * 128 + t0 + r32];
          const GAS v2u* up = (const GAS v2u*)(Z + grow * 4096 + g * 128 + 4 * hi); GAS v4u* op = (GAS v4u*)(GT + grow * DM + g * 128 + 8 * hi);
#pragma unroll
          for (int d0 = 0; d0 < 4; ++d0) { float v[16];
#pragma unroll
            for (int q = 0; q < 4; ++q) { const v2u uw = up[d0 * 8 + q * 2];
                v[4 * q + 0] = bflo(uw.x) * (o[d0][4 * q + 0] + bias); v[4 * q + 1] = bfhi(uw.x) * (o[d0][4 * q + 1] + bias);
                v[4 * q + 2] = bflo(uw.y) * (o[d0][4 * q + 2] + bias); v[4 * q + 3] = bfhi(uw.y) * (o[d0][4 * q + 3] + bias); }
#pragma unroll
            for (int hf = 0; hf < 2; ++hf) { const unsigned a0 = fox::cvtpk(v[8 * hf + 0], v[8 * hf + 1]), a1 = fox::cvtpk(v[8 * hf + 2], v[8 * hf + 3]), b0 = fox::cvtpk(v[8 * hf + 4], v[8 * hf + 5]), b1 = fox::cvtpk(v[8 * hf + 6], v[8 * hf + 7]);
                auto r0 = __builtin_amdgcn_permlane32_swap(a0, b0, false, false); auto r1 = __builtin_amdgcn_permlane32_swap(a1, b1, false, false);
                v4u w; w.x = r0[0]; w.y = r1[0]; w.z = r0[1]; w.w = r1[1];
                op[d0 * 4 + hf * 2] = w; } } }
        __syncthreads();
    }
}
__device__ __forceinline__ float silu1(float v) { return v * __builtin_amdgcn_rcpf(1.0f + __builtin_amdgcn_exp2f(v * -1.4426950408889634f)); }
__device__ __forceinline__ void fix_phase(Frame& F, const float* HALO, const float* cw, const float* cb, bf16* ACT) {
    constexpr int C4 = DFF / 4;
    for (int item = F.bid * (NWAVES * 64) + F.tid; item < (MTOK / 256) * C4; item += F.G * NWAVES * 64) {
        const int pm = item / C4, c4 = (item % C4) * 4; if ((pm & 15) == 0) continue;
        f32x4 r0[2], r1[2];
#pragma unroll
        for (int part = 0; part < 2; ++part) { const int col = part * DFF + c4;
            const f32x4 am2 = *(const GAS f32x4*)(HALO + ((size_t)(pm - 1) * 4 + 2) * NFF2 + col), am1 = *(const GAS f32x4*)(HALO + ((size_t)(pm - 1) * 4 + 3) * NFF2 + col);
            const f32x4 a0 = *(const GAS f32x4*)(HALO + ((size_t)pm * 4 + 0) * NFF2 + col), a1 = *(const GAS f32x4*)(HALO + ((size_t)pm * 4 + 1) * NFF2 + col);
            const f32x4 w0 = *(const GAS f32x4*)(cw + col), w1 = *(const GAS f32x4*)(cw + NFF2 + col), w2 = *(const GAS f32x4*)(cw + 2 * NFF2 + col), b = *(const GAS f32x4*)(cb + col);
            r0[part] = b + w0 * am2 + w1 * am1 + w2 * a0; r1[part] = b + w0 * am1 + w1 * a0 + w2 * a1; }
        v2u o0, o1;
        o0.x = pk2(silu1(r0[0].x) * r0[1].x, silu1(r0[0].y) * r0[1].y); o0.y = pk2(silu1(r0[0].z) * r0[1].z, silu1(r0[0].w) * r0[1].w);
        o1.x = pk2(silu1(r1[0].x) * r1[1].x, silu1(r1[0].y) * r1[1].y); o1.y = pk2(silu1(r1[0].z) * r1[1].z, silu1(r1[0].w) * r1[1].w);
        *(GAS v2u*)(ACT + ((size_t)pm * 256) * DFF + c4) = o0; *(GAS v2u*)(ACT + ((size_t)pm * 256 + 1) * DFF + c4) = o1;
    }
}
constexpr int NPHASE = 1 + DEPTH * 9 + 1;
struct Args { const float* in[19]; float* out; unsigned char* ws; int ph_lo, ph_hi; };
static_assert(sizeof(Args) == 19 * 8 + 8 + 8 + 8, "Args has no padding bytes");
#ifndef MK_EN
#define MK_EN 0xffffffffu
#endif
#define EN(k) (((MK_EN) >> (k)) & 1u)
#ifndef MK_KREP
#define MK_KREP 1
#endif
#ifndef MK_REP
#define MK_REP 0u
#endif
#define REPN(k) ((((MK_REP) >> (k)) & 1u) ? 2 : 1)
#define W_MOD   ((float*)((unsigned char*)F.wsg + WS_MOD))
#define W_H     ((bf16*)((unsigned char*)F.wsg + WS_H))
#define W_Q     ((bf16*)((unsigned char*)F.wsg + WS_R))
#define W_K     ((bf16*)((unsigned char*)F.wsg + WS_R + 128 * MiB))
#define W_V     ((bf16*)((unsigned char*)F.wsg + WS_R + 256 * MiB))
#define W_Z     ((bf16*)((unsigned char*)F.wsg + WS_R))
#define W_ACT   ((bf16*)((unsigned char*)F.wsg + WS_R))
#define W_HALO  ((float*)((unsigned char*)F.wsg + WS_R + 344 * MiB))
#define W_LOGF  ((float*)((unsigned char*)F.wsg + WS_LOGF))
#define W_FB    ((float*)((unsigned char*)F.wsg + WS_FB))
#define W_VRSTD ((float*)((unsigned char*)F.wsg + WS_VRSTD))
#define W_MODI  (W_MOD + (size_t)i * 8 * 12288)
#define X_IN    ((i == 0) ? F.in(IN_X) : (const float*)(float*)F.outg)
__global__ void __launch_bounds__(NWAVES * 64, 2) mega_fwd(Args args) {
    extern __shared__ __attribute__((aligned(16))) unsigned char lds[];
    Frame F;
    F.lds = (LAS unsigned char*)lds; F.ldsg = (char*)lds;
    F.MISC = (volatile LAS unsigned*)(F.lds + MISC_OFF);
    for (int u = threadIdx.x; u < (LDS_BYTES - LDSCTL_OFF) / 4; u += NWAVES * 64) ((LAS unsigned*)(F.lds + LDSCTL_OFF))[u] = 0u;
    __syncthreads();
    if (threadIdx.x == 0) {
        const int G = gridDim.x, bx = blockIdx.x; const unsigned long long kp = (unsigned long long)__builtin_amdgcn_kernarg_segment_ptr(), wp = (unsigned long long)args.ws, op = (unsigned long long)args.out;
        F.MISC[MW_BID] = (unsigned)bx; F.MISC[MW_G] = (unsigned)G; F.MISC[MW_VCU] = (unsigned)((G % 8 == 0) ? (bx % 8) * (G / 8) + bx / 8 : bx);
        F.MISC[MW_INP] = (unsigned)kp; F.MISC[MW_INP_HI] = (unsigned)(kp >> 32); F.MISC[MW_WS] = (unsigned)wp; F.MISC[MW_WS_HI] = (unsigned)(wp >> 32); F.MISC[MW_OUT] = (unsigned)op; F.MISC[MW_OUT_HI] = (unsigned)(op >> 32);
    }
    __syncthreads();
    XcdBarrier bar; bar.bar = (unsigned*)(args.ws + WS_CTL) + CW_BAR; bar.x = 0; bar.st = nullptr;
    if (!MK_PER_PHASE) bar = xcd_barrier_post((unsigned*)(args.ws + WS_CTL) + CW_BAR, F.MISC + 8);
    const int lo = args.ph_lo, hi = args.ph_hi;
    int ph = 0;
#define RUN() (lo <= ph && ph < hi && relaunder(F))
#define SEAM() do { if (!MK_PER_PHASE) { if (lo <= ph && ph + 1 < hi) { relaunder(F); bar.bar = (unsigned*)((unsigned char*)F.wsg + WS_CTL) + CW_BAR; asm volatile("" : "+s"(bar.x)); xcd_barrier(bar); } } ++ph; } while (0)

    if (EN(0) && RUN()) for (int rep_ = 0; rep_ < REPN(0); ++rep_) pro_phase(F);
    SEAM();
    for (int i = 0; i < DEPTH; ++i) {
        const int j = i >> 1;
        if (EN(1) && RUN()) for (int rep_ = 0; rep_ < REPN(1); ++rep_) norm_phase(F, X_IN, F.in(IN_MIXG) + i * DM, W_MODI, W_MODI + DM, W_H);
        SEAM();
        if ((i & 1) == 0) {
            if (EN(2) && RUN()) for (int rep_ = 0; rep_ < REPN(2); ++rep_) {
                fg_phase(F, W_H, (const bf16*)((unsigned char*)F.wsg + WS_WF) + (size_t)j * 16 * DM, F.in(IN_ABF) + j * 16, W_LOGF);
                pg8::Gemm g{W_H, (const bf16*)((unsigned char*)F.wsg + WS_WQKV) + (size_t)j * 6144 * DM, MTOK, 6144, DM}; pg8::StaticOrder S; S.init(MTOK, 6144, F.G, F.bid);
                pg8::EpiQKV E{W_Q, (size_t)(64 * MiB), fox::QSCALE};
                pg8::gemm_phase<pg8::EpiQKV, pg8::StaticOrder, true, true>(F.lds + RING_OFF, g, S, E);
            }
            SEAM();
            if (EN(3) && RUN()) for (int rep_ = 0; rep_ < REPN(3); ++rep_) cum_phase(F, W_LOGF, W_FB);
            SEAM();
            if (EN(4) && RUN()) for (int rep_ = 0; rep_ < REPN(4); ++rep_) fox::att_phase(F.ldsg + RING_OFF, (const fox::bf16*)W_Q, (const fox::bf16*)W_K, (const fox::bf16*)W_V, (fox::bf16*)W_H, W_FB, F.bid, F.G);
            SEAM();
            if (EN(5) && RUN()) for (int rep_ = 0; rep_ < REPN(5); ++rep_) {
                pg8::Gemm g{W_H, (const bf16*)((unsigned char*)F.wsg + WS_WO) + (size_t)j * DM * DM, MTOK, DM, DM}; pg8::StaticOrder S; S.init(MTOK, DM, F.G, F.bid);
                pg8::EpiRes E{X_IN, (float*)F.outg, W_MODI + 2 * DM, 12288};
                pg8::gemm_phase<pg8::EpiRes, pg8::StaticOrder, true, true>(F.lds + RING_OFF, g, S, E);
            }
            SEAM();
        } else {
            if (EN(6) && RUN()) for (int rep_ = 0; rep_ < REPN(6); ++rep_) {
                pg8::Gemm g{W_H, (const bf16*)((unsigned char*)F.wsg + WS_WGI) + (size_t)j * 4096 * DM, MTOK, 4096, DM}; pg8::StaticOrder S; S.init(MTOK, 4096, F.G, F.bid);
                pg8::EpiStore<1> E{W_Z, 4096};
                pg8::gemm_phase<pg8::EpiStore<1>, pg8::StaticOrder, true, true>(F.lds + RING_OFF, g, S, E);
            }
            SEAM();
            if (EN(7) && RUN()) for (int rep_ = 0; rep_ < REPN(7); ++rep_) vstat_phase(F, W_Z, W_VRSTD);
            SEAM();
            if (EN(8) && RUN()) for (int rep_ = 0; rep_ < REPN(8); ++rep_) gate_phase(F, W_Z, W_VRSTD, F.in(IN_GVG) + j * DM, F.in(IN_GWS) + (size_t)j * 16 * 128 * 128, F.in(IN_GBS) + j * 16 * 128, W_H);
            SEAM();
            if (EN(9) && RUN()) for (int rep_ = 0; rep_ < REPN(9); ++rep_) {
                pg8::Gemm g{W_H, (const bf16*)((unsigned char*)F.wsg + WS_WGO) + (size_t)j * DM * DM, MTOK, DM, DM}; pg8::StaticOrder S; S.init(MTOK, DM, F.G, F.bid);
                pg8::EpiRes E{X_IN, (float*)F.outg, W_MODI + 2 * DM, 12288};
                pg8::gemm_phase<pg8::EpiRes, pg8::StaticOrder, true, true>(F.lds + RING_OFF, g, S, E);
            }
            SEAM();
        }
        if (EN(10) && RUN()) for (int rep_ = 0; rep_ < REPN(10); ++rep_) norm_phase(F, (float*)F.outg, F.in(IN_FFNG) + i * DM, W_MODI + 3 * DM, W_MODI + 4 * DM, W_H);
        SEAM();
        if (EN(11) && RUN()) for (int rep_ = 0; rep_ < REPN(11); ++rep_) {
            pg8::Gemm g{W_H, (const bf16*)((unsigned char*)F.wsg + WS_WF1) + (size_t)i * NFF2 * DM, MTOK, NFF2, DM}; pg8::StaticOrder S; S.init(MTOK, NFF2, F.G, F.bid);
            pg8::EpiConv E{W_ACT, F.in(IN_FCW) + (size_t)i * 3 * NFF2, F.in(IN_FCB) + (size_t)i * NFF2, W_HALO, (LAS float*)(F.lds + XCH_OFF)};
            pg8::gemm_phase<pg8::EpiConv, pg8::StaticOrder, true, true, MK_KREP>(F.lds + RING_OFF, g, S, E);
        }
        SEAM();
        if (EN(12) && RUN()) for (int rep_ = 0; rep_ < REPN(12); ++rep_) fix_phase(F, W_HALO, F.in(IN_FCW) + (size_t)i * 3 * NFF2, F.in(IN_FCB) + (size_t)i * NFF2, W_ACT);
        SEAM();
        if (EN(13) && RUN()) for (int rep_ = 0; rep_ < REPN(13); ++rep_) {
            pg8::Gemm g{W_ACT, (const bf16*)((unsigned char*)F.wsg + WS_WF2) + (size_t)i * DM * DFF, MTOK, DM, DFF}; pg8::StaticOrder S; S.init(MTOK, DM, F.G, F.bid);
            pg8::EpiRes E{(float*)F.outg, (float*)F.outg, W_MODI + 5 * DM, 12288};
            pg8::gemm_phase<pg8::EpiRes, pg8::StaticOrder, true, true>(F.lds + RING_OFF, g, S, E);
        }
        SEAM();
    }
    if (EN(14) && RUN()) for (int rep_ = 0; rep_ < REPN(14); ++rep_) normf_phase(F, (float*)F.outg, F.in(IN_FING));
#undef RUN
#undef SEAM
}

extern "C" void kernel_launch(void* const* d_in, const int* in_sizes, int n_in, void* d_out, int out_size, void* d_ws, size_t ws_size, hipStream_t stream) {
    static int grid = 0;
    if (grid == 0) {
        if (n_in != 19 || out_size != MTOK * DM || ws_size < WS_END) { fprintf(stderr, "kernel_launch: unexpected shapes (n_in %d, out %d, ws %zu < %zu)\n", n_in, out_size, ws_size, (size_t)WS_END); grid = -1; return; }
        int dev = 0, cus = 0, per_cu = 0;
        if (hipGetDevice(&dev) != hipSuccess || hipDeviceGetAttribute(&cus, hipDeviceAttributeMultiprocessorCount, dev) != hipSuccess) { grid = -1; return; }
        if (hipFuncSetAttribute((const void*)mega_fwd, hipFuncAttributeMaxDynamicSharedMemorySize, LDS_BYTES) != hipSuccess) { fprintf(stderr, "kernel_launch: hipFuncSetAttribute failed\n"); grid = -1; return; }
        if (hipOccupancyMaxActiveBlocksPerMultiprocessor(&per_cu, (const void*)mega_fwd, NWAVES * 64, LDS_BYTES) != hipSuccess || per_cu < 1) { fprintf(stderr, "kernel_launch: occupancy query says %d\n", per_cu); }
        (void)hipGetLastError();
        grid = cus;
    }
    if (grid < 0) return;
    if (hipMemsetAsync((char*)d_ws + WS_CTL, 0, CTL_ZERO_BYTES, stream) != hipSuccess) return;
    Args a{};
    for (int i = 0; i < 19; ++i) a.in[i] = (const float*)d_in[i];
    a.out = (float*)d_out; a.ws = (unsigned char*)d_ws;
#if MK_PER_PHASE
    for (int p = 0; p < NPHASE; ++p) { a.ph_lo = p; a.ph_hi = p + 1; hipLaunchKernelGGL(mega_fwd, dim3(grid), dim3(NWAVES * 64), LDS_BYTES, stream, a); }
#else
    a.ph_lo = 0; a.ph_hi = NPHASE; hipLaunchKernelGGL(mega_fwd, dim3(grid), dim3(NWAVES * 64), LDS_BYTES, stream, a);
#endif
}
```

Before: 13.71 ms.

## Fuse RMSNorm/adaLN into GEMM epilogues via row sum-of-squares atomics and bf16 residual

Removes the standalone norm phases and the vstat phase. Each residual epilogue now accumulates per-row sum-of-squares into fixed-point 64-bit atomics, and the consuming GEMM applies the rstd and a per-batch bias through a RowAffine epilogue. Norm gains and adaLN scale are folded into the weights and a precomputed bias. The residual stream moves to bf16 in the workspace, halving residual traffic and cutting grid barriers, at the cost of lower-precision accumulation of x and atomics contention. Per-tile epilogue constants are staged into LDS ahead of time with global_load_lds.

```diff
diff --git a/kernel.hip b/kernel.hip
--- a/kernel.hip
+++ b/kernel.hip
@@ -42,6 +42,32 @@
     f32x2 o; o.x = v.x < 0.f ? m.x : r.x; o.y = v.y < 0.f ? m.y : r.y; return o;
 }
 
+struct RowAffine {
+    const unsigned long long* rss; const float* biasb;
+    int bpitch; PG8_LAS float* T;
+    template <bool UPGATE> __device__ __forceinline__ void stage(const Unit& u, int p, int wid, int lane) const {
+        if (wid == 0 || wid == 2) __builtin_amdgcn_global_load_lds((const unsigned*)(rss + (size_t)u.pm * BM + wid * 64 + lane * 2), (PG8_LAS unsigned*)(T + p * 768 + wid * 128), 16, 0, 0);
+        if (wid == 1) { const int b = (u.pm * BM) >> 12;
+            const int col = UPGATE ? ((lane < 32) ? (u.pn * 128 + lane * 4) : (5504 + u.pn * 128 + (lane - 32) * 4)) : (u.pn * BM + lane * 4);
+            __builtin_amdgcn_global_load_lds((const unsigned*)(biasb + (size_t)b * bpitch + col), (PG8_LAS unsigned*)(T + p * 768 + 512), 16, 0, 0); }
+    }
+    __device__ __forceinline__ void apply(f32x4 (&acc)[2][2][4][2], int p, int wr, int wc, int fr, int fq) const {
+        const PG8_LAS unsigned long long* Tr = (const PG8_LAS unsigned long long*)(T + p * 768) + wr * 64 + fr; const PG8_LAS float* Tb = T + p * 768 + 512 + wc * 32 + 8 * fq;
+        float rs[2][4];
+#pragma unroll
+        for (int ai = 0; ai < 2; ++ai)
+#pragma unroll
+            for (int m = 0; m < 4; ++m) rs[ai][m] = __builtin_amdgcn_rsqf((float)Tr[ai * HALF + m * 16] * (1.0f / (1048576.0f * 2048.0f)) + 1e-6f);
+#pragma unroll
+        for (int bj = 0; bj < 2; ++bj)
+#pragma unroll
+            for (int n = 0; n < 2; ++n) { const f32x4 bv = *(const PG8_LAS f32x4*)(Tb + bj * HALF + 4 * n);
+#pragma unroll
+                for (int ai = 0; ai < 2; ++ai)
+#pragma unroll
+                    for (int m = 0; m < 4; ++m) acc[ai][bj][m][n] = acc[ai][bj][m][n] * rs[ai][m] + bv; }
+    }
+};
 __device__ __forceinline__ float gelu_tanh1(float v) {
     const float u = v * (0.7978845608f + 0.0356774081f * v * v);
     const float e = __builtin_amdgcn_exp2f(u * -2.8853900818f);
@@ -49,26 +75,40 @@
 }
 template <int ACT  > struct EpiStore {
     static constexpr bool PERM = true, AFTER_DRAIN = false;
-    bf16_t* O; int ldc;
-    __device__ __forceinline__ void operator()(const f32x4 (&acc)[2][2][4][2], const Unit& u, int wr, int wc, int fr, int fq) const {
-        const int row0 = u.pm * BM + wr * 64 + fr, col0 = u.pn * BM + wc * 32 + 8 * fq;
+    bf16_t* O; int ldc; RowAffine ra; unsigned long long* vss;
+    __device__ __forceinline__ void stage(const Unit& u, int p, int wid, int lane) const { ra.stage<false>(u, p, wid, lane); }
+    __device__ __forceinline__ void operator()(f32x4 (&acc)[2][2][4][2], const Unit& u, int p, int wr, int wc, int fr, int fq) const {
+        ra.apply(acc, p, wr, wc, fr, fq);
+        const int row0 = u.pm * BM + wr * 64 + fr, col0 = u.pn * BM + wc * 32 + 8 * fq; float ssq[8];
 #pragma unroll
         for (int ai = 0; ai < 2; ++ai)
 #pragma unroll
-            for (int m = 0; m < 4; ++m) { bf16_t* rowp = O + (size_t)(row0 + ai * HALF + m * 16) * ldc + col0;
+            for (int m = 0; m < 4; ++m) { bf16_t* rowp = O + (size_t)(row0 + ai * HALF + m * 16) * ldc + col0; float s = 0.f;
 #pragma unroll
                 for (int bj = 0; bj < 2; ++bj) { f32x4 v0 = acc[ai][bj][m][0], v1 = acc[ai][bj][m][1];
                     if (ACT == 1) {
 #pragma unroll
                         for (int j = 0; j < 4; ++j) { v0[j] = gelu_tanh1(v0[j]); v1[j] = gelu_tanh1(v1[j]); } }
+                    s += (v0[0] * v0[0] + v0[1] * v0[1]) + (v0[2] * v0[2] + v0[3] * v0[3]) + (v1[0] * v1[0] + v1[1] * v1[1]) + (v1[2] * v1[2] + v1[3] * v1[3]);
                     u32x4 w; w.x = cvt_pk_bf16(v0[0], v0[1]); w.y = cvt_pk_bf16(v0[2], v0[3]); w.z = cvt_pk_bf16(v1[0], v1[1]); w.w = cvt_pk_bf16(v1[2], v1[3]);
-                    *(u32x4*)(rowp + bj * HALF) = w; } }
+                    *(u32x4*)(rowp + bj * HALF) = w; }
+                ssq[ai * 4 + m] = s; }
+        if (vss && u.pn >= 8) {
+#pragma unroll
+            for (int k = 0; k < 8; ++k) ssq[k] += __shfl_xor(ssq[k], 16);
+#pragma unroll
+            for (int k = 0; k < 8; ++k) ssq[k] += __shfl_xor(ssq[k], 32);
+            if (fq == 0) {
+#pragma unroll
+                for (int k = 0; k < 8; ++k) __hip_atomic_fetch_add(vss + row0 + (k >> 2) * HALF + (k & 3) * 16, (unsigned long long)(ssq[k] * 1048576.0f), __ATOMIC_RELAXED, __HIP_MEMORY_SCOPE_AGENT); } }
     }
 };
 struct EpiQKV {
     static constexpr bool PERM = true, AFTER_DRAIN = false;
-    bf16_t* QKV; size_t tstride; float qscale;
-    __device__ __forceinline__ void operator()(const f32x4 (&acc)[2][2][4][2], const Unit& u, int wr, int wc, int fr, int fq) const {
+    bf16_t* QKV; size_t tstride; float qscale; RowAffine ra;
+    __device__ __forceinline__ void stage(const Unit& u, int p, int wid, int lane) const { ra.stage<false>(u, p, wid, lane); }
+    __device__ __forceinline__ void operator()(f32x4 (&acc)[2][2][4][2], const Unit& u, int p, int wr, int wc, int fr, int fq) const {
+        ra.apply(acc, p, wr, wc, fr, fq);
         const int tok0 = u.pm * BM, b = tok0 >> 12, s0 = (tok0 & 4095) + wr * 64 + fr;
         const int colt = u.pn * BM, t = colt >> 11, hd0 = (colt & 2047) >> 7;
         bf16_t* base = QKV + (size_t)t * tstride; const float sc = t == 0 ? qscale : 1.0f;
@@ -83,25 +123,49 @@
     }
 };
 struct EpiRes {
-    static constexpr bool PERM = false, AFTER_DRAIN = false;
-    const float* xin; float* xout; const float* gate; int gpitch;
-    __device__ __forceinline__ void operator()(const f32x4 (&acc)[2][2][4][2], const Unit& u, int wr, int wc, int fr, int fq) const {
-        const int row0 = u.pm * BM + wr * 64 + fr, col0 = u.pn * BM + wc * 32 + 4 * fq, b = (u.pm * BM) >> 12;
-        f32x4 gv[2][2];
+    static constexpr bool PERM = true, AFTER_DRAIN = false;
+    bf16_t* xb; const float* gate; int gpitch; bf16_t* xg; const float* gn; const float* scn; unsigned long long* rss; PG8_LAS float* T;
+    __device__ __forceinline__ void stage(const Unit& u, int p, int wid, int lane) const { const int b = (u.pm * BM) >> 12, c = u.pn * BM + lane * 4;
+        if (wid == 0) __builtin_amdgcn_global_load_lds((const unsigned*)(gate + (size_t)b * gpitch + c), (PG8_LAS unsigned*)(T + p * 768), 16, 0, 0);
+        if (wid == 1 && xg) __builtin_amdgcn_global_load_lds((const unsigned*)(gn + c), (PG8_LAS unsigned*)(T + p * 768 + 256), 16, 0, 0);
+        if (wid == 2 && xg) __builtin_amdgcn_global_load_lds((const unsigned*)(scn + (size_t)b * gpitch + c), (PG8_LAS unsigned*)(T + p * 768 + 512), 16, 0, 0); }
+    __device__ __forceinline__ void operator()(const f32x4 (&acc)[2][2][4][2], const Unit& u, int p, int wr, int wc, int fr, int fq) const {
+        const int row0 = u.pm * BM + wr * 64 + fr, col0 = u.pn * BM + wc * 32 + 8 * fq; const PG8_LAS float* Tc = T + p * 768 + wc * 32 + 8 * fq;
+        u32x4 xbuf[3][2];
+#define ER_LOAD(k) do { const size_t off_ = (size_t)(row0 + ((k) >> 2) * HALF + ((k) & 3) * 16) * 2048 + col0; _Pragma("unroll") for (int bj = 0; bj < 2; ++bj) xbuf[(k) % 3][bj] = *(const u32x4*)(xb + off_ + bj * HALF); } while (0)
+        ER_LOAD(0); ER_LOAD(1);
+        f32x4 gv[2][2], gs[2][2];
 #pragma unroll
         for (int bj = 0; bj < 2; ++bj)
 #pragma unroll
-            for (int n = 0; n < 2; ++n) gv[bj][n] = *(const f32x4*)(gate + (size_t)b * gpitch + col0 + bj * HALF + n * 16);
-#pragma unroll
-        for (int ai = 0; ai < 2; ++ai)
-#pragma unroll
-            for (int m = 0; m < 4; ++m) { const size_t off = (size_t)(row0 + ai * HALF + m * 16) * 2048 + col0;
-#pragma unroll
-                for (int bj = 0; bj < 2; ++bj)
-#pragma unroll
-                    for (int n = 0; n < 2; ++n) { const f32x4 xo = *(const f32x4*)(xin + off + bj * HALF + n * 16);
-                        *(f32x4*)(xout + off + bj * HALF + n * 16) = xo + gv[bj][n] * acc[ai][bj][m][n]; }
-                asm volatile("" ::: "memory"); }
+            for (int n = 0; n < 2; ++n) { gv[bj][n] = *(const PG8_LAS f32x4*)(Tc + bj * HALF + n * 4);
+                gs[bj][n] = xg ? *(const PG8_LAS f32x4*)(Tc + 256 + bj * HALF + n * 4) * (*(const PG8_LAS f32x4*)(Tc + 512 + bj * HALF + n * 4) + 1.0f) : (f32x4){0.f, 0.f, 0.f, 0.f}; }
+        float ss[8];
+#pragma unroll
+        for (int k = 0; k < 8; ++k) { const int ai = k >> 2, m = k & 3, row = row0 + ai * HALF + m * 16; const size_t off = (size_t)row * 2048 + col0; float s = 0.f;
+            if (k + 2 < 8) ER_LOAD(k + 2);
+            __builtin_amdgcn_sched_barrier(0);
+#pragma unroll
+            for (int bj = 0; bj < 2; ++bj) { const u32x4 xw = xbuf[k % 3][bj];
+                const f32x4 x0 = (f32x4){__builtin_bit_cast(float, xw.x << 16), __builtin_bit_cast(float, xw.x & 0xffff0000u), __builtin_bit_cast(float, xw.y << 16), __builtin_bit_cast(float, xw.y & 0xffff0000u)};
+                const f32x4 x1 = (f32x4){__builtin_bit_cast(float, xw.z << 16), __builtin_bit_cast(float, xw.z & 0xffff0000u), __builtin_bit_cast(float, xw.w << 16), __builtin_bit_cast(float, xw.w & 0xffff0000u)};
+                const f32x4 o0 = x0 + gv[bj][0] * acc[ai][bj][m][0], o1 = x1 + gv[bj][1] * acc[ai][bj][m][1];
+                u32x4 w; w.x = cvt_pk_bf16(o0[0], o0[1]); w.y = cvt_pk_bf16(o0[2], o0[3]); w.z = cvt_pk_bf16(o1[0], o1[1]); w.w = cvt_pk_bf16(o1[2], o1[3]);
+                *(u32x4*)(xb + off + bj * HALF) = w;
+                if (xg) { const f32x4 y0 = o0 * gs[bj][0], y1 = o1 * gs[bj][1]; u32x4 g; g.x = cvt_pk_bf16(y0[0], y0[1]); g.y = cvt_pk_bf16(y0[2], y0[3]); g.z = cvt_pk_bf16(y1[0], y1[1]); g.w = cvt_pk_bf16(y1[2], y1[3]);
+                    *(u32x4*)(xg + off + bj * HALF) = g;
+                    s += (o0[0] * o0[0] + o0[1] * o0[1]) + (o0[2] * o0[2] + o0[3] * o0[3]) + (o1[0] * o1[0] + o1[1] * o1[1]) + (o1[2] * o1[2] + o1[3] * o1[3]); } }
+            ss[k] = s;
+            __builtin_amdgcn_sched_barrier(0); }
+#undef ER_LOAD
+        if (xg) {
+#pragma unroll
+            for (int k = 0; k < 8; ++k) ss[k] += __shfl_xor(ss[k], 16);
+#pragma unroll
+            for (int k = 0; k < 8; ++k) ss[k] += __shfl_xor(ss[k], 32);
+            if (fq == 0) {
+#pragma unroll
+                for (int k = 0; k < 8; ++k) __hip_atomic_fetch_add(rss + row0 + (k >> 2) * HALF + (k & 3) * 16, (unsigned long long)(ss[k] * 1048576.0f), __ATOMIC_RELAXED, __HIP_MEMORY_SCOPE_AGENT); } }
     }
 };
 __device__ __forceinline__ int f2i(float v) { return __builtin_bit_cast(int, v); }
@@ -110,9 +174,11 @@
 template <int SH> __device__ __forceinline__ float dpp_shr_fill(float fill, float cur) { return i2f(__builtin_amdgcn_update_dpp(f2i(fill), f2i(cur), 0x110 + SH, 0xf, 0xf, false)); }
 struct EpiConv {
     static constexpr bool PERM = true, AFTER_DRAIN = false;
-    bf16_t* ACT; const float* cw; const float* cb; float* HALO; PG8_LAS float* X;
-    __device__ __forceinline__ void operator()(f32x4 (&acc)[2][2][4][2], const Unit& u, int wr, int wc, int fr, int fq) const {
+    bf16_t* ACT; const float* cw; const float* cb; float* HALO; PG8_LAS float* X; RowAffine ra;
+    __device__ __forceinline__ void stage(const Unit& u, int p, int wid, int lane) const { ra.stage<true>(u, p, wid, lane); }
+    __device__ __forceinline__ void operator()(f32x4 (&acc)[2][2][4][2], const Unit& u, int p, int wr, int wc, int fr, int fq) const {
         const int tcol = wc * 32 + 8 * fq, ch0 = u.pn * 128 + tcol;
+        ra.apply(acc, p, wr, wc, fr, fq);
 #if defined(MK_KREP) && MK_KREP > 1
 #pragma unroll
         for (int ai = 0; ai < 2; ++ai)
@@ -205,6 +271,7 @@
 #define PG8_SCHED __builtin_amdgcn_sched_barrier(0)
     Unit cur, nxt; int ui = 0;
     if (!S.next(0, cur)) return;
+    E.stage(cur, 0, wid, lane);
     f32x4 acc[2][2][4][2];
 #pragma unroll
     for (int a = 0; a < 2; ++a)
@@ -269,8 +336,9 @@
             }
         }
         if constexpr (ALIGN_EPI) { if (wr == 0) PG8_BAR; }
-        if constexpr (!Epi::AFTER_DRAIN) { E(acc, cur, wr, wc, fr, fq); S.done(cur); }
+        if constexpr (!Epi::AFTER_DRAIN) { E(acc, cur, ui & 1, wr, wc, fr, fq); S.done(cur); }
         if (!has_next) break;
+        E.stage(nxt, (ui + 1) & 1, wid, lane);
 #pragma unroll
         for (int a = 0; a < 2; ++a)
 #pragma unroll
@@ -573,25 +641,31 @@
 #define MK_PER_PHASE 0
 #endif
 constexpr size_t MiB = 1u << 20;
-constexpr size_t WS_CTL = 0, CTL_ZERO_BYTES = 1 * MiB;
-constexpr size_t WS_MOD = 1 * MiB;
-constexpr size_t WS_LOGF = 3 * MiB;
-constexpr size_t WS_FB = 5 * MiB;
-constexpr size_t WS_VRSTD = 7 * MiB;
-constexpr size_t WS_WF = 7 * MiB + 512 * 1024;
-constexpr size_t WS_WQKV = 8 * MiB;
-constexpr size_t WS_WO = 56 * MiB;
-constexpr size_t WS_WGI = 72 * MiB;
-constexpr size_t WS_WGO = 104 * MiB;
-constexpr size_t WS_WF1 = 120 * MiB;
-constexpr size_t WS_WF2 = 292 * MiB;
-constexpr size_t WS_H = 378 * MiB;
-constexpr size_t WS_R = 506 * MiB;
+constexpr size_t WS_CTL = 0, CTL_ZERO_BYTES = 3 * MiB + 512 * 1024;
+constexpr size_t WS_RSS = 1 * MiB;
+constexpr size_t WS_VSS = 3 * MiB;
+constexpr size_t WS_MOD = 3 * MiB + 512 * 1024;
+constexpr size_t WS_SHT = 5 * MiB;
+constexpr size_t WS_BIASV = 5 * MiB + 512 * 1024;
+constexpr size_t WS_LOGF = 7 * MiB + 512 * 1024;
+constexpr size_t WS_FB = 9 * MiB + 512 * 1024;
+constexpr size_t WS_WQKV = 12 * MiB;
+constexpr size_t WQKV_STRIDE = 25 * MiB / 2;
+constexpr size_t WS_WO = 62 * MiB;
+constexpr size_t WS_WGI = 78 * MiB;
+constexpr size_t WS_WGO = 110 * MiB;
+constexpr size_t WS_WF1 = 126 * MiB;
+constexpr size_t WS_WF2 = 298 * MiB;
+constexpr size_t WS_H = 384 * MiB;
+constexpr size_t WS_H2 = 512 * MiB;
+constexpr size_t WS_XB = 640 * MiB;
+constexpr size_t WS_R = 768 * MiB;
 constexpr size_t WS_END = WS_R + 384 * MiB;
+constexpr int BV_QKVF = 0, BV_GI = 2 * 8 * NQKVF, BV_F1 = BV_GI + 2 * 8 * 4096;
 constexpr int CW_TMO = 0, CW_BAR = 4096;
 
 constexpr int RING_OFF = 0, RING_BYTES = 131072, XCH_OFF = 131072;
-constexpr int LDSCTL_OFF = 143360, MISC_OFF = LDSCTL_OFF + 320;
+constexpr int LDSCTL_OFF = 146432, MISC_OFF = LDSCTL_OFF + 320;
 constexpr int LDS_BYTES = 147456;
 
 #define GAS __attribute__((address_space(1)))
@@ -602,6 +676,9 @@
 typedef float f32x4 __attribute__((ext_vector_type(4)));
 typedef short bf16x8 __attribute__((ext_vector_type(8)));
 typedef GAS unsigned gu32;
+typedef unsigned long long u64;
+constexpr float FIXS = 1048576.0f, FIXI = 1.0f / (1048576.0f * 2048.0f);
+__device__ __forceinline__ float rstd_of(u64 v) { return __builtin_amdgcn_rsqf((float)v * FIXI + 1e-6f); }
 #define RLX_AGENT __ATOMIC_RELAXED, __HIP_MEMORY_SCOPE_AGENT
 #define LDS_WAIT() asm volatile("s_waitcnt lgkmcnt(0)" ::: "memory")
 #define VM_WAIT() asm volatile("s_waitcnt vmcnt(0)" ::: "memory")
@@ -712,12 +789,12 @@
             *(GAS v4u*)(WT + (size_t)(dst_row0 + n) * K + k0 + 8 * c) = o; } }
     LDS_WAIT(); asm volatile("" ::: "memory");
 }
-__device__ __forceinline__ void pro_phase(Frame& F) {
+__device__ __forceinline__ void pro_a_phase(Frame& F) {
     __syncthreads();
     {
         LAS float* cact = (LAS float*)(F.lds + RING_OFF);
         LAS float* red = (LAS float*)(F.lds + RING_OFF + 65536);
-        float* mod = (float*)((unsigned char*)F.wsg + WS_MOD);
+        float* mod = (float*)((unsigned char*)F.wsg + WS_MOD); float* sht = (float*)((unsigned char*)F.wsg + WS_SHT);
         for (int item = F.bid; item < 192; item += F.G) {
             for (int idx = F.tid; idx < NBATCH * DM; idx += NWAVES * 64) { const int b = idx >> 11, k = idx & 2047; const float v = F.in(IN_C)[idx]; cact[k * 8 + b] = v / (1.0f + __expf(-v)); }
             __syncthreads();
@@ -737,84 +814,113 @@
 #pragma unroll
             for (int b = 0; b < 8; ++b) *(LAS f32x4*)(red + (F.wave * 8 + b) * 256 + F.lane * 4) = acc[b];
             __syncthreads();
-            for (int o = F.tid; o < 2048; o += NWAVES * 64) { const int b = o >> 8, col = o & 255; float s = 0.f;
+            for (int o = F.tid; o < 2048; o += NWAVES * 64) { const int b = o >> 8, col = o & 255, gc = nbase + col; float s = 0.f;
 #pragma unroll
                 for (int w = 0; w < 8; ++w) s += red[(w * 8 + b) * 256 + col];
-                mod[((size_t)i * 8 + b) * 12288 + nbase + col] = s + F.in(IN_MODB)[i * 12288 + nbase + col]; }
+                s += F.in(IN_MODB)[i * 12288 + gc];
+                mod[((size_t)i * 8 + b) * 12288 + gc] = s;
+                if (gc < DM) sht[((size_t)(2 * i) * DM + gc) * 8 + b] = s;
+                else if (gc >= 3 * DM && gc < 4 * DM) sht[((size_t)(2 * i + 1) * DM + (gc - 3 * DM)) * 8 + b] = s; }
             __syncthreads();
         }
     }
     LAS float* scr = (LAS float*)(F.lds + RING_OFF + F.wave * 16384);
     const int gw = F.vcu * NWAVES + F.wave, NGW = F.G * NWAVES;
-    constexpr int I_QKV = 32 * 192, I_F = 32, I_O = 32 * 64, I_GI = 32 * 128, I_GO = 32 * 64, I_F1 = 32 * 344, I_F2 = 86 * 64;
-    constexpr int NITEMS = 2 * (I_QKV + I_F + I_O + I_GI + I_GO) + 4 * (I_F1 + I_F2);
-    bf16* Wqkv = (bf16*)((unsigned char*)F.wsg + WS_WQKV); bf16* Wf = (bf16*)((unsigned char*)F.wsg + WS_WF); bf16* Wo = (bf16*)((unsigned char*)F.wsg + WS_WO); bf16* Wgi = (bf16*)((unsigned char*)F.wsg + WS_WGI);
-    bf16* Wgo = (bf16*)((unsigned char*)F.wsg + WS_WGO); bf16* Wf1 = (bf16*)((unsigned char*)F.wsg + WS_WF1); bf16* Wf2 = (bf16*)((unsigned char*)F.wsg + WS_WF2);
+    constexpr int I_O = 32 * 64, I_GO = 32 * 64, I_F2 = 86 * 64;
+    constexpr int NITEMS = 2 * (I_O + I_GO) + 4 * I_F2;
+    bf16* Wo = (bf16*)((unsigned char*)F.wsg + WS_WO); bf16* Wgo = (bf16*)((unsigned char*)F.wsg + WS_WGO); bf16* Wf2 = (bf16*)((unsigned char*)F.wsg + WS_WF2);
     for (int it = gw; it < NITEMS; it += NGW) {
         int r = it;
-        if (r < 2 * I_QKV) { const int j = r / I_QKV, q = r % I_QKV, kb = q / 192, nb = q % 192;
-            transpose_item(F.in(IN_AWIN) + (size_t)j * DM * NQKVF, NQKVF, DM, Wqkv + (size_t)j * 6144 * DM, 64 * kb, 32 * nb, 32 * nb, 32, scr, F.lane); continue; } r -= 2 * I_QKV;
-        if (r < 2 * I_F) { const int j = r / I_F, kb = r % I_F;
-            transpose_item(F.in(IN_AWIN) + (size_t)j * DM * NQKVF, NQKVF, DM, Wf + (size_t)j * 16 * DM, 64 * kb, 6144, 0, 16, scr, F.lane); continue; } r -= 2 * I_F;
         if (r < 2 * I_O) { const int j = r / I_O, q = r % I_O, kb = q / 64, nb = q % 64;
             transpose_item(F.in(IN_AWO) + (size_t)j * DM * DM, DM, DM, Wo + (size_t)j * DM * DM, 64 * kb, 32 * nb, 32 * nb, 32, scr, F.lane); continue; } r -= 2 * I_O;
-        if (r < 2 * I_GI) { const int j = r / I_GI, q = r % I_GI, kb = q / 128, nb = q % 128;
-            transpose_item(F.in(IN_GWIN) + (size_t)j * DM * 4096, 4096, DM, Wgi + (size_t)j * 4096 * DM, 64 * kb, 32 * nb, 32 * nb, 32, scr, F.lane); continue; } r -= 2 * I_GI;
         if (r < 2 * I_GO) { const int j = r / I_GO, q = r % I_GO, kb = q / 64, nb = q % 64;
             transpose_item(F.in(IN_GWO) + (size_t)j * DM * DM, DM, DM, Wgo + (size_t)j * DM * DM, 64 * kb, 32 * nb, 32 * nb, 32, scr, F.lane); continue; } r -= 2 * I_GO;
-        if (r < 4 * I_F1) { const int j = r / I_F1, q = r % I_F1, kb = q / 344, nb = q % 344;
-            const int n0 = 32 * nb, isup = n0 >= DFF, cch = n0 - isup * DFF;
-            transpose_item(F.in(IN_FWIN) + (size_t)j * DM * NFF2, NFF2, DM, Wf1 + (size_t)j * NFF2 * DM, 64 * kb, n0, 256 * (cch >> 7) + 128 * isup + (cch & 127), 32, scr, F.lane); continue; } r -= 4 * I_F1;
         { const int j = r / I_F2, q = r % I_F2, kb = q / 64, nb = q % 64;
             transpose_item(F.in(IN_FWOUT) + (size_t)j * DFF * DM, DM, DFF, Wf2 + (size_t)j * DM * DFF, 64 * kb, 32 * nb, 32 * nb, 32, scr, F.lane); }
     }
 }
-__device__ __forceinline__ void norm_phase(Frame& F, const float* xin, const float* g, const float* shift, const float* scale, bf16* H) {
+__device__ __forceinline__ void strip_item(const float* W, int ldw, bf16* WT, int n0, int dst_row0, int ncols, const float* sht, float* bias, int bpitch, LAS float* scr, int lane) {
+    const int nl = lane & 31, bh = lane >> 5, c = lane & 7;
+    f32x4 acc = (f32x4){0.f, 0.f, 0.f, 0.f};
+    for (int kb = 0; kb < DM / 64; ++kb) { const int k0 = 64 * kb;
+#pragma unroll 8
+        for (int i = 0; i < 32; ++i) { const int kk = 2 * i + (lane >> 5); if (nl < ncols) scr[kk * 33 + nl] = W[(size_t)(k0 + kk) * ldw + n0 + nl]; }
+        LDS_WAIT(); asm volatile("" ::: "memory");
+#pragma unroll
+        for (int j = 0; j < 4; ++j) { const int n = (lane >> 3) + 8 * j; const LAS float* s = scr + (8 * c) * 33 + n;
+            if (n < ncols) { v4u o; o.x = pk2(s[0 * 33], s[1 * 33]); o.y = pk2(s[2 * 33], s[3 * 33]); o.z = pk2(s[4 * 33], s[5 * 33]); o.w = pk2(s[6 * 33], s[7 * 33]);
+                *(GAS v4u*)(WT + (size_t)(dst_row0 + n) * DM + k0 + 8 * c) = o; } }
+        const GAS f32x4* sp = (const GAS f32x4*)(sht + (size_t)k0 * 8 + 4 * bh);
+#pragma unroll 8
+        for (int kk = 0; kk < 64; ++kk) acc += sp[kk * 2] * scr[kk * 33 + nl];
+        LDS_WAIT(); asm volatile("" ::: "memory");
+    }
+    if (nl < ncols) {
+#pragma unroll
+        for (int e = 0; e < 4; ++e) bias[(size_t)(4 * bh + e) * bpitch + n0 + nl] = acc[e]; }
+}
+__device__ __forceinline__ void pro_b_phase(Frame& F) {
+    LAS float* scr = (LAS float*)(F.lds + RING_OFF + F.wave * 16384);
+    const int gw = F.vcu * NWAVES + F.wave, NGW = F.G * NWAVES;
+    constexpr int S_QKV = 193, S_GI = 128, S_F1 = 344, NSTRIPS = 2 * (S_QKV + S_GI) + 4 * S_F1;
+    const float* sht = (const float*)((unsigned char*)F.wsg + WS_SHT); float* bv = (float*)((unsigned char*)F.wsg + WS_BIASV);
+    bf16* Wqkv = (bf16*)((unsigned char*)F.wsg + WS_WQKV); bf16* Wgi = (bf16*)((unsigned char*)F.wsg + WS_WGI); bf16* Wf1 = (bf16*)((unsigned char*)F.wsg + WS_WF1);
+    for (int it = gw; it < NSTRIPS; it += NGW) {
+        int r = it;
+        if (r < 2 * S_QKV) { const int j = r / S_QKV, nb = r % S_QKV;
+            strip_item(F.in(IN_AWIN) + (size_t)j * DM * NQKVF, NQKVF, Wqkv + (size_t)j * WQKV_STRIDE, 32 * nb, 32 * nb, nb == 192 ? 16 : 32, sht + (size_t)(4 * j) * DM * 8, bv + BV_QKVF + (size_t)j * 8 * NQKVF, NQKVF, scr, F.lane); continue; } r -= 2 * S_QKV;
+        if (r < 2 * S_GI) { const int j = r / S_GI, nb = r % S_GI;
+            strip_item(F.in(IN_GWIN) + (size_t)j * DM * 4096, 4096, Wgi + (size_t)j * 4096 * DM, 32 * nb, 32 * nb, 32, sht + (size_t)(4 * j + 2) * DM * 8, bv + BV_GI + (size_t)j * 8 * 4096, 4096, scr, F.lane); continue; } r -= 2 * S_GI;
+        { const int i = r / S_F1, nb = r % S_F1, n0 = 32 * nb, isup = n0 >= DFF, cch = n0 - isup * DFF;
+            strip_item(F.in(IN_FWIN) + (size_t)i * DM * NFF2, NFF2, Wf1 + (size_t)i * NFF2 * DM, n0, 256 * (cch >> 7) + 128 * isup + (cch & 127), 32, sht + (size_t)(2 * i + 1) * DM * 8, bv + BV_F1 + (size_t)i * 8 * NFF2, NFF2, scr, F.lane); }
+    }
+}
+__device__ __forceinline__ void xg0_phase(Frame& F, const float* xin, const float* g, const float* scale, bf16* XG, bf16* XB, u64* rss) {
     const int gw = F.vcu * NWAVES + F.wave, NGW = F.G * NWAVES;
     for (int rb = gw; rb < MTOK / 16; rb += NGW) {
         const int b = (rb * 16) >> 12;
-        f32x4 gs[8], sh[8];
-#pragma unroll
-        for (int j = 0; j < 8; ++j) { const int c4 = F.lane + 64 * j;
-            gs[j] = ((const GAS f32x4*)g)[c4] * (((const GAS f32x4*)(scale + (size_t)b * 12288))[c4] + 1.0f); sh[j] = ((const GAS f32x4*)(shift + (size_t)b * 12288))[c4]; }
+        f32x4 gs[8];
+#pragma unroll
+        for (int j = 0; j < 8; ++j) { const int c4 = F.lane + 64 * j; gs[j] = ((const GAS f32x4*)g)[c4] * (((const GAS f32x4*)(scale + (size_t)b * 12288))[c4] + 1.0f); }
         for (int r = 0; r < 16; ++r) { const size_t row = (size_t)rb * 16 + r;
             const GAS f32x4* xr = (const GAS f32x4*)(xin + row * DM) + F.lane;
             f32x4 v[8]; float ss = 0.f;
 #pragma unroll
             for (int j = 0; j < 8; ++j) { v[j] = xr[64 * j]; ss += (v[j].x * v[j].x + v[j].y * v[j].y) + (v[j].z * v[j].z + v[j].w * v[j].w); }
-            const float rstd = 1.0f / sqrtf(wave_sum(ss) * (1.0f / DM) + EPS);
-            GAS v2u* o8 = (GAS v2u*)(H + row * DM) + F.lane;
-#pragma unroll
-            for (int j = 0; j < 8; ++j) { const f32x4 o = v[j] * rstd * gs[j] + sh[j]; v2u w; w.x = pk2(o.x, o.y); w.y = pk2(o.z, o.w); o8[64 * j] = w; } }
-    }
-}
-__device__ __forceinline__ void normf_phase(Frame& F, float* x, const float* g) {
+            ss = wave_sum(ss); if (F.lane == 0) rss[row] = (u64)(ss * FIXS);
+            GAS v2u* o8 = (GAS v2u*)(XG + row * DM) + F.lane; GAS v2u* x8 = (GAS v2u*)(XB + row * DM) + F.lane;
+#pragma unroll
+            for (int j = 0; j < 8; ++j) { const f32x4 o = v[j] * gs[j]; v2u w; w.x = pk2(o.x, o.y); w.y = pk2(o.z, o.w); o8[64 * j] = w; v2u q; q.x = pk2(v[j].x, v[j].y); q.y = pk2(v[j].z, v[j].w); x8[64 * j] = q; } }
+    }
+}
+__device__ __forceinline__ void normf_phase(Frame& F, const bf16* XB, const float* g, float* out) {
     const int gw = F.vcu * NWAVES + F.wave, NGW = F.G * NWAVES;
     for (int rb = gw; rb < MTOK / 16; rb += NGW) {
         f32x4 gs[8];
 #pragma unroll
         for (int j = 0; j < 8; ++j) gs[j] = ((const GAS f32x4*)g)[F.lane + 64 * j];
         for (int r = 0; r < 16; ++r) { const size_t row = (size_t)rb * 16 + r;
-            GAS f32x4* xr = (GAS f32x4*)(x + row * DM) + F.lane;
+            const GAS v2u* xr = (const GAS v2u*)(XB + row * DM) + F.lane; GAS f32x4* orow = (GAS f32x4*)(out + row * DM) + F.lane;
             f32x4 v[8]; float ss = 0.f;
 #pragma unroll
-            for (int j = 0; j < 8; ++j) { v[j] = xr[64 * j]; ss += (v[j].x * v[j].x + v[j].y * v[j].y) + (v[j].z * v[j].z + v[j].w * v[j].w); }
+            for (int j = 0; j < 8; ++j) { const v2u w = xr[64 * j]; v[j] = (f32x4){bflo(w.x), bfhi(w.x), bflo(w.y), bfhi(w.y)}; ss += (v[j].x * v[j].x + v[j].y * v[j].y) + (v[j].z * v[j].z + v[j].w * v[j].w); }
             const float rstd = 1.0f / sqrtf(wave_sum(ss) * (1.0f / DM) + EPS);
 #pragma unroll
-            for (int j = 0; j < 8; ++j) xr[64 * j] = v[j] * rstd * gs[j]; }
-    }
-}
-__device__ __forceinline__ void fg_phase(Frame& F, const bf16* H, const bf16* Wf, const float* bfv, float* LOGF) {
+            for (int j = 0; j < 8; ++j) orow[64 * j] = v[j] * rstd * gs[j]; }
+    }
+}
+__device__ __forceinline__ void fg_phase(Frame& F, const bf16* XG, const bf16* Wf, const float* bfv, const u64* rss, const float* biasf  , float* LOGF) {
     const int gw = F.vcu * NWAVES + F.wave, NGW = F.G * NWAVES, fr = F.lane & 15, fq = F.lane >> 4;
     for (int rb = gw; rb < MTOK / 16; rb += NGW) {
-        const GAS bf16x8* ap = (const GAS bf16x8*)(H + ((size_t)rb * 16 + fr) * DM + fq * 8);
+        const GAS bf16x8* ap = (const GAS bf16x8*)(XG + ((size_t)rb * 16 + fr) * DM + fq * 8);
         const GAS bf16x8* bp = (const GAS bf16x8*)(Wf + (size_t)fr * DM + fq * 8);
         f32x4 acc = (f32x4){0.f, 0.f, 0.f, 0.f};
 #pragma unroll 8
         for (int ks = 0; ks < 64; ++ks) acc = __builtin_amdgcn_mfma_f32_16x16x32_bf16(bp[ks * 4], ap[ks * 4], acc, 0, 0, 0);
-        const f32x4 bb = *(const GAS f32x4*)(bfv + 4 * fq); f32x4 o;
-#pragma unroll
-        for (int i = 0; i < 4; ++i) { const float z = acc[i] + bb[i]; o[i] = fminf(z, 0.f) - log1pf(__expf(-fabsf(z))); }
+        const int b = (rb * 16) >> 12; const float rs = rstd_of(rss[(size_t)rb * 16 + fr]);
+        const f32x4 bb = *(const GAS f32x4*)(bfv + 4 * fq) + *(const GAS f32x4*)(biasf + (size_t)b * NQKVF + 4 * fq); f32x4 o;
+#pragma unroll
+        for (int i = 0; i < 4; ++i) { const float z = acc[i] * rs + bb[i]; o[i] = fminf(z, 0.f) - log1pf(__expf(-fabsf(z))); }
         *(GAS f32x4*)(LOGF + ((size_t)rb * 16 + fr) * 16 + 4 * fq) = o;
     }
 }
@@ -833,18 +939,6 @@
 #pragma unroll
         for (int i = 0; i < 16; ++i) q[i] = (f32x4){-(excl + v[4 * i]) * 1.4426950408889634f, -(excl + v[4 * i + 1]) * 1.4426950408889634f, -(excl + v[4 * i + 2]) * 1.4426950408889634f, -(excl + v[4 * i + 3]) * 1.4426950408889634f};
     }
-}
-__device__ __forceinline__ void vstat_phase(Frame& F, const bf16* Z, float* VRSTD) {
-    const int gw = F.vcu * NWAVES + F.wave, NGW = F.G * NWAVES;
-    for (int rb = gw; rb < MTOK / 16; rb += NGW)
-        for (int r = 0; r < 16; ++r) { const size_t row = (size_t)rb * 16 + r;
-            const GAS v4u* vp = (const GAS v4u*)(Z + row * 4096 + 2048) + F.lane; float ss = 0.f;
-#pragma unroll
-            for (int j = 0; j < 4; ++j) { const v4u w = vp[64 * j];
-#pragma unroll
-                for (int e = 0; e < 4; ++e) { const float a = bflo(w[e]), c = bfhi(w[e]); ss += a * a + c * c; } }
-            const float rstd = 1.0f / sqrtf(wave_sum(ss) * (1.0f / DM) + EPS);
-            if (F.lane == 0) VRSTD[row] = rstd; }
 }
 template <int VB>
 __device__ __forceinline__ void gate_pv(fox::f32x16* o, int vb0, fox::bf16x8 pa0, fox::bf16x8 pa1, fox::bf16x8 pa2, fox::bf16x8 pa3) {
@@ -861,7 +955,7 @@
 #undef PV_D0
 #undef TRRD
 }
-__device__ __forceinline__ void gate_phase(Frame& F, const bf16* Z, const float* VRSTD, const float* vg, const float* Ws, const float* bs, bf16* GT) {
+__device__ __forceinline__ void gate_phase(Frame& F, const bf16* Z, const u64* VSS, const float* vg, const float* Ws, const float* bs, bf16* GT) {
     using fox::bf16x8; using fox::f32x16;
     const int r32 = F.lane & 31, hi = F.lane >> 5, c = F.wave >> 2, t0 = 32 * (F.wave & 3);
     const int vb0 = (int)(uintptr_t)(F.ldsg + RING_OFF) + c * 32768 + fox::v_rd_base(F.lane);
@@ -877,7 +971,7 @@
                 aw[ks] = __builtin_bit_cast(bf16x8, w); } }
 #pragma unroll 2
         for (int ps = 0; ps < 8; ++ps) { const int idx = ps * (NWAVES * 64) + F.tid, row = idx >> 4, c8 = (idx & 15) * 8, s = row & 127;
-            const v4u w = *(const GAS v4u*)(Z + (row0 + row) * 4096 + 2048 + g * 128 + c8); const float rs = VRSTD[row0 + row];
+            const v4u w = *(const GAS v4u*)(Z + (row0 + row) * 4096 + 2048 + g * 128 + c8); const float rs = rstd_of(VSS[row0 + row]);
             const f32x4 g0 = *(const GAS f32x4*)(vg + g * 128 + c8), g1 = *(const GAS f32x4*)(vg + g * 128 + c8 + 4);
             v4u o; o.x = pk2(bflo(w.x) * rs * g0.x, bfhi(w.x) * rs * g0.y); o.y = pk2(bflo(w.y) * rs * g0.z, bfhi(w.y) * rs * g0.w);
                    o.z = pk2(bflo(w.z) * rs * g1.x, bfhi(w.z) * rs * g1.y); o.w = pk2(bflo(w.w) * rs * g1.z, bfhi(w.w) * rs * g1.w);
@@ -920,7 +1014,7 @@
         *(GAS v2u*)(ACT + ((size_t)pm * 256) * DFF + c4) = o0; *(GAS v2u*)(ACT + ((size_t)pm * 256 + 1) * DFF + c4) = o1;
     }
 }
-constexpr int NPHASE = 1 + DEPTH * 9 + 1;
+constexpr int NPHASE = 2 + 2 * 7 + 2 * 6 + 1;
 struct Args { const float* in[19]; float* out; unsigned char* ws; int ph_lo, ph_hi; };
 static_assert(sizeof(Args) == 19 * 8 + 8 + 8 + 8, "Args has no padding bytes");
 #ifndef MK_EN
@@ -944,9 +1038,14 @@
 #define W_HALO  ((float*)((unsigned char*)F.wsg + WS_R + 344 * MiB))
 #define W_LOGF  ((float*)((unsigned char*)F.wsg + WS_LOGF))
 #define W_FB    ((float*)((unsigned char*)F.wsg + WS_FB))
-#define W_VRSTD ((float*)((unsigned char*)F.wsg + WS_VRSTD))
+#define W_VSS(n) ((u64*)((unsigned char*)F.wsg + WS_VSS) + (size_t)(n) * MTOK)
+#define W_XB    ((bf16*)((unsigned char*)F.wsg + WS_XB))
+#define W_H2    ((bf16*)((unsigned char*)F.wsg + WS_H2))
+#define W_RSS(n) ((u64*)((unsigned char*)F.wsg + WS_RSS) + (size_t)(n) * MTOK)
+#define W_BIASV ((float*)((unsigned char*)F.wsg + WS_BIASV))
 #define W_MODI  (W_MOD + (size_t)i * 8 * 12288)
-#define X_IN    ((i == 0) ? F.in(IN_X) : (const float*)(float*)F.outg)
+#define XOUT_(k) W_XB
+#define XG_(k, p) (p)
 __global__ void __launch_bounds__(NWAVES * 64, 2) mega_fwd(Args args) {
     extern __shared__ __attribute__((aligned(16))) unsigned char lds[];
     Frame F;
@@ -967,53 +1066,50 @@
 #define RUN() (lo <= ph && ph < hi && relaunder(F))
 #define SEAM() do { if (!MK_PER_PHASE) { if (lo <= ph && ph + 1 < hi) { relaunder(F); bar.bar = (unsigned*)((unsigned char*)F.wsg + WS_CTL) + CW_BAR; asm volatile("" : "+s"(bar.x)); xcd_barrier(bar); } } ++ph; } while (0)
 
-    if (EN(0) && RUN()) for (int rep_ = 0; rep_ < REPN(0); ++rep_) pro_phase(F);
+    if (EN(0) && RUN()) for (int rep_ = 0; rep_ < REPN(0); ++rep_) pro_a_phase(F);
+    SEAM();
+    if (EN(1) && RUN()) for (int rep_ = 0; rep_ < REPN(1); ++rep_) { pro_b_phase(F); xg0_phase(F, F.in(IN_X), F.in(IN_MIXG), W_MOD + DM, W_H, W_XB, W_RSS(0)); }
     SEAM();
     for (int i = 0; i < DEPTH; ++i) {
         const int j = i >> 1;
-        if (EN(1) && RUN()) for (int rep_ = 0; rep_ < REPN(1); ++rep_) norm_phase(F, X_IN, F.in(IN_MIXG) + i * DM, W_MODI, W_MODI + DM, W_H);
-        SEAM();
         if ((i & 1) == 0) {
-            if (EN(2) && RUN()) for (int rep_ = 0; rep_ < REPN(2); ++rep_) {
-                fg_phase(F, W_H, (const bf16*)((unsigned char*)F.wsg + WS_WF) + (size_t)j * 16 * DM, F.in(IN_ABF) + j * 16, W_LOGF);
-                pg8::Gemm g{W_H, (const bf16*)((unsigned char*)F.wsg + WS_WQKV) + (size_t)j * 6144 * DM, MTOK, 6144, DM}; pg8::StaticOrder S; S.init(MTOK, 6144, F.G, F.bid);
-                pg8::EpiQKV E{W_Q, (size_t)(64 * MiB), fox::QSCALE};
+            if (EN(3) && RUN()) for (int rep_ = 0; rep_ < REPN(3); ++rep_) {
+                const bf16* wq = (const bf16*)((unsigned char*)F.wsg + WS_WQKV) + (size_t)j * WQKV_STRIDE; const float* bvq = W_BIASV + BV_QKVF + (size_t)j * 8 * NQKVF;
+                fg_phase(F, W_H, wq + (size_t)6144 * DM, F.in(IN_ABF) + j * 16, W_RSS(2 * i), bvq + 6144, W_LOGF);
+                pg8::Gemm g{W_H, wq, MTOK, 6144, DM}; pg8::StaticOrder S; S.init(MTOK, 6144, F.G, F.bid);
+                pg8::EpiQKV E{W_Q, (size_t)(64 * MiB), fox::QSCALE, pg8::RowAffine{W_RSS(2 * i), bvq, NQKVF, (LAS float*)(F.lds + XCH_OFF + 8192)}};
                 pg8::gemm_phase<pg8::EpiQKV, pg8::StaticOrder, true, true>(F.lds + RING_OFF, g, S, E);
             }
             SEAM();
-            if (EN(3) && RUN()) for (int rep_ = 0; rep_ < REPN(3); ++rep_) cum_phase(F, W_LOGF, W_FB);
+            if (EN(4) && RUN()) for (int rep_ = 0; rep_ < REPN(4); ++rep_) cum_phase(F, W_LOGF, W_FB);
             SEAM();
-            if (EN(4) && RUN()) for (int rep_ = 0; rep_ < REPN(4); ++rep_) fox::att_phase(F.ldsg + RING_OFF, (const fox::bf16*)W_Q, (const fox::bf16*)W_K, (const fox::bf16*)W_V, (fox::bf16*)W_H, W_FB, F.bid, F.G);
+            if (EN(5) && RUN()) for (int rep_ = 0; rep_ < REPN(5); ++rep_) fox::att_phase(F.ldsg + RING_OFF, (const fox::bf16*)W_Q, (const fox::bf16*)W_K, (const fox::bf16*)W_V, (fox::bf16*)W_H, W_FB, F.bid, F.G);
             SEAM();
-            if (EN(5) && RUN()) for (int rep_ = 0; rep_ < REPN(5); ++rep_) {
+            if (EN(6) && RUN()) for (int rep_ = 0; rep_ < REPN(6); ++rep_) {
                 pg8::Gemm g{W_H, (const bf16*)((unsigned char*)F.wsg + WS_WO) + (size_t)j * DM * DM, MTOK, DM, DM}; pg8::StaticOrder S; S.init(MTOK, DM, F.G, F.bid);
-                pg8::EpiRes E{X_IN, (float*)F.outg, W_MODI + 2 * DM, 12288};
+                pg8::EpiRes E{XOUT_(6), W_MODI + 2 * DM, 12288, XG_(6, W_H2), F.in(IN_FFNG) + i * DM, W_MODI + 4 * DM, W_RSS(2 * i + 1), (LAS float*)(F.lds + XCH_OFF)};
                 pg8::gemm_phase<pg8::EpiRes, pg8::StaticOrder, true, true>(F.lds + RING_OFF, g, S, E);
             }
             SEAM();
         } else {
-            if (EN(6) && RUN()) for (int rep_ = 0; rep_ < REPN(6); ++rep_) {
+            if (EN(7) && RUN()) for (int rep_ = 0; rep_ < REPN(7); ++rep_) {
                 pg8::Gemm g{W_H, (const bf16*)((unsigned char*)F.wsg + WS_WGI) + (size_t)j * 4096 * DM, MTOK, 4096, DM}; pg8::StaticOrder S; S.init(MTOK, 4096, F.G, F.bid);
-                pg8::EpiStore<1> E{W_Z, 4096};
+                pg8::EpiStore<1> E{W_Z, 4096, pg8::RowAffine{W_RSS(2 * i), W_BIASV + BV_GI + (size_t)j * 8 * 4096, 4096, (LAS float*)(F.lds + XCH_OFF + 8192)}, W_VSS(j)};
                 pg8::gemm_phase<pg8::EpiStore<1>, pg8::StaticOrder, true, true>(F.lds + RING_OFF, g, S, E);
             }
             SEAM();
-            if (EN(7) && RUN()) for (int rep_ = 0; rep_ < REPN(7); ++rep_) vstat_phase(F, W_Z, W_VRSTD);
+            if (EN(9) && RUN()) for (int rep_ = 0; rep_ < REPN(9); ++rep_) gate_phase(F, W_Z, W_VSS(j), F.in(IN_GVG) + j * DM, F.in(IN_GWS) + (size_t)j * 16 * 128 * 128, F.in(IN_GBS) + j * 16 * 128, W_H);
             SEAM();
-            if (EN(8) && RUN()) for (int rep_ = 0; rep_ < REPN(8); ++rep_) gate_phase(F, W_Z, W_VRSTD, F.in(IN_GVG) + j * DM, F.in(IN_GWS) + (size_t)j * 16 * 128 * 128, F.in(IN_GBS) + j * 16 * 128, W_H);
-            SEAM();
-            if (EN(9) && RUN()) for (int rep_ = 0; rep_ < REPN(9); ++rep_) {
+            if (EN(10) && RUN()) for (int rep_ = 0; rep_ < REPN(10); ++rep_) {
                 pg8::Gemm g{W_H, (const bf16*)((unsigned char*)F.wsg + WS_WGO) + (size_t)j * DM * DM, MTOK, DM, DM}; pg8::StaticOrder S; S.init(MTOK, DM, F.G, F.bid);
-                pg8::EpiRes E{X_IN, (float*)F.outg, W_MODI + 2 * DM, 12288};
+                pg8::EpiRes E{XOUT_(10), W_MODI + 2 * DM, 12288, XG_(10, W_H2), F.in(IN_FFNG) + i * DM, W_MODI + 4 * DM, W_RSS(2 * i + 1), (LAS float*)(F.lds + XCH_OFF)};
                 pg8::gemm_phase<pg8::EpiRes, pg8::StaticOrder, true, true>(F.lds + RING_OFF, g, S, E);
             }
             SEAM();
         }
-        if (EN(10) && RUN()) for (int rep_ = 0; rep_ < REPN(10); ++rep_) norm_phase(F, (float*)F.outg, F.in(IN_FFNG) + i * DM, W_MODI + 3 * DM, W_MODI + 4 * DM, W_H);
-        SEAM();
         if (EN(11) && RUN()) for (int rep_ = 0; rep_ < REPN(11); ++rep_) {
-            pg8::Gemm g{W_H, (const bf16*)((unsigned char*)F.wsg + WS_WF1) + (size_t)i * NFF2 * DM, MTOK, NFF2, DM}; pg8::StaticOrder S; S.init(MTOK, NFF2, F.G, F.bid);
-            pg8::EpiConv E{W_ACT, F.in(IN_FCW) + (size_t)i * 3 * NFF2, F.in(IN_FCB) + (size_t)i * NFF2, W_HALO, (LAS float*)(F.lds + XCH_OFF)};
+            pg8::Gemm g{W_H2, (const bf16*)((unsigned char*)F.wsg + WS_WF1) + (size_t)i * NFF2 * DM, MTOK, NFF2, DM}; pg8::StaticOrder S; S.init(MTOK, NFF2, F.G, F.bid);
+            pg8::EpiConv E{W_ACT, F.in(IN_FCW) + (size_t)i * 3 * NFF2, F.in(IN_FCB) + (size_t)i * NFF2, W_HALO, (LAS float*)(F.lds + XCH_OFF), pg8::RowAffine{W_RSS(2 * i + 1), W_BIASV + BV_F1 + (size_t)i * 8 * NFF2, NFF2, (LAS float*)(F.lds + XCH_OFF + 8192)}};
             pg8::gemm_phase<pg8::EpiConv, pg8::StaticOrder, true, true, MK_KREP>(F.lds + RING_OFF, g, S, E);
         }
         SEAM();
@@ -1021,12 +1117,13 @@
         SEAM();
         if (EN(13) && RUN()) for (int rep_ = 0; rep_ < REPN(13); ++rep_) {
             pg8::Gemm g{W_ACT, (const bf16*)((unsigned char*)F.wsg + WS_WF2) + (size_t)i * DM * DFF, MTOK, DM, DFF}; pg8::StaticOrder S; S.init(MTOK, DM, F.G, F.bid);
-            pg8::EpiRes E{(float*)F.outg, (float*)F.outg, W_MODI + 5 * DM, 12288};
+            const int in_ = i < DEPTH - 1 ? i + 1 : i;
+            pg8::EpiRes E{XOUT_(13), W_MODI + 5 * DM, 12288, XG_(13, i < DEPTH - 1 ? W_H : (bf16*)nullptr), F.in(IN_MIXG) + in_ * DM, W_MOD + (size_t)in_ * 8 * 12288 + DM, W_RSS(2 * in_), (LAS float*)(F.lds + XCH_OFF)};
             pg8::gemm_phase<pg8::EpiRes, pg8::StaticOrder, true, true>(F.lds + RING_OFF, g, S, E);
         }
         SEAM();
     }
-    if (EN(14) && RUN()) for (int rep_ = 0; rep_ < REPN(14); ++rep_) normf_phase(F, (float*)F.outg, F.in(IN_FING));
+    if (EN(14) && RUN()) normf_phase(F, W_XB, F.in(IN_FING), (float*)F.outg);
 #undef RUN
 #undef SEAM
 }
```

New measurement: 13.28 ms. 1.03x faster.
